# Optimization experiments

Hardware: AMD Instinct MI355X
Metric: run time of the kernel (lower is better)

The kernel has to match this reference:

```python
import math
import jax, jax.numpy as jnp
from jax import lax

D_MODEL = 2048
BATCH = 4
SEQ = 2048
DEPTH = 2

HEAD_DIM = 64
GROUP_WIDTH = D_MODEL // 4
CONV_WIDTH = GROUP_WIDTH
CONV_K = 3
SWA_HEADS = GROUP_WIDTH // HEAD_DIM
SWA_KV_HEADS = max(1, SWA_HEADS // 4)
SWA_GROUP = SWA_HEADS // SWA_KV_HEADS
SWA_WIDTH = SWA_HEADS * HEAD_DIM
SWA_KV_WIDTH = SWA_KV_HEADS * HEAD_DIM
SWA_WINDOW = 128
DIL_HEADS = GROUP_WIDTH // HEAD_DIM
DIL_WIDTH = DIL_HEADS * HEAD_DIM
DIL_PAIRS = ((128, 1), (512, 4), (2048, 16))
RWKV_HEADS = GROUP_WIDTH // HEAD_DIM
RWKV_WIDTH = RWKV_HEADS * HEAD_DIM
DECAY_LORA = 64
ICLR_LORA = 64
VRES_LORA = 32
GATE_LORA = 128
RWKV_IN_WIDTH = 3 * RWKV_WIDTH + DECAY_LORA + ICLR_LORA + GATE_LORA
MIX_WIDTH = CONV_WIDTH + SWA_WIDTH + DIL_WIDTH + RWKV_WIDTH
IN_SPLITS = (CONV_WIDTH, CONV_WIDTH, CONV_WIDTH,
             SWA_WIDTH, SWA_KV_WIDTH, SWA_KV_WIDTH,
             DIL_WIDTH, DIL_WIDTH, DIL_WIDTH,
             RWKV_IN_WIDTH)
IN_WIDTH = sum(IN_SPLITS)
D_FF = 4 * D_MODEL
BLK = 128
NUM_BUCKETS = 32
BUCKET_MAX_DIST = 128
N_ATTN_HEADS = SWA_HEADS + DIL_HEADS
RMS_EPS = 1e-6
LN_X_EPS = 64e-5
NEG = -1e30


def split_cols(t, sizes):
    out, start = [], 0
    for s in sizes:
        out.append(t[..., start:start + s])
        start += s
    return out


def rms_norm(x, g, eps=RMS_EPS):
    xf = x.astype(jnp.float32)
    y = xf * lax.rsqrt(jnp.mean(xf * xf, axis=-1, keepdims=True) + eps)
    return y.astype(x.dtype) * g


def t5_bucket(dist):
    dist = jnp.maximum(dist, 0)
    max_exact = NUM_BUCKETS // 2
    scaled = jnp.log(jnp.maximum(dist, 1).astype(jnp.float32) / max_exact) / math.log(BUCKET_MAX_DIST / max_exact)
    large = max_exact + (scaled * (NUM_BUCKETS - max_exact)).astype(jnp.int32)
    large = jnp.minimum(large, NUM_BUCKETS - 1)
    return jnp.where(dist < max_exact, dist, large)


def block_rel_bias(table_cols, stride):
    dist = BLK + jnp.arange(BLK)[:, None] - jnp.arange(2 * BLK)[None, :]
    bucket = t5_bucket(dist * stride)
    return jnp.transpose(table_cols[bucket].astype(jnp.float32), (2, 0, 1))


def banded_attention(q, k, v, bias, max_dist, sink=None):
    n, hk, g, seq, dh = q.shape
    nb = -(-seq // BLK)
    pad = nb * BLK - seq
    qb = jnp.pad(q, ((0, 0), (0, 0), (0, 0), (0, pad), (0, 0))).reshape(n, hk, g, nb, BLK, dh)

    def windows(t):
        tb = jnp.pad(t, ((0, 0), (0, 0), (BLK, pad), (0, 0))).reshape(n, hk, nb + 1, BLK, dh)
        return jnp.concatenate([tb[:, :, :-1], tb[:, :, 1:]], axis=3)

    kw, vw = windows(k), windows(v)
    s = jnp.einsum('nhgiqd,nhikd->nhgiqk', qb, kw, preferred_element_type=jnp.float32) * (dh ** -0.5)
    s = s + bias[None, :, :, None]
    dist = BLK + jnp.arange(BLK)[:, None] - jnp.arange(2 * BLK)[None, :]
    kpos = (jnp.arange(nb)[:, None] - 1) * BLK + jnp.arange(2 * BLK)[None, :]
    valid = ((dist >= 0) & (dist <= max_dist))[None] & (kpos >= 0)[:, None, :]
    s = jnp.where(valid, s, NEG)
    m = jnp.max(s, axis=-1, keepdims=True)
    if sink is not None:
        sk = sink.astype(jnp.float32)[None, :, :, None, None, None]
        m = jnp.maximum(m, sk)
    p = jnp.exp(s - m)
    den = jnp.sum(p, axis=-1, keepdims=True)
    if sink is not None:
        den = den + jnp.exp(sk - m)
    o = jnp.einsum('nhgiqk,nhikd->nhgiqd', p, vw.astype(jnp.float32)) / den
    lse = (m + jnp.log(den))[..., 0]
    o = o.reshape(n, hk, g, nb * BLK, dh)[:, :, :, :seq].astype(q.dtype)
    lse = lse.reshape(n, hk, g, nb * BLK)[..., :seq]
    return o, lse


def dilate(t, r):
    b, h, s, d = t.shape
    return t.reshape(b, h, s // r, r, d).transpose(0, 3, 1, 2, 4).reshape(b * r, h, s // r, d)


def undilate(t, r):
    br, h, l, d = t.shape
    return t.reshape(br // r, r, h, l, d).transpose(0, 2, 3, 1, 4).reshape(br // r, h, l * r, d)


def short_conv_mixer(gate_b, gate_c, u, conv_w):
    z = gate_c * u
    z = lax.conv_general_dilated(z, conv_w[:, None, :], (1,), [(CONV_K - 1, 0)],
                                 dimension_numbers=('NWC', 'WIO', 'NWC'),
                                 feature_group_count=CONV_WIDTH)
    return gate_b * z


def swa_mixer(q, k, v, q_gain, k_gain, sink, bias):
    bsz, seq, _ = q.shape
    q = rms_norm(q.reshape(bsz, seq, SWA_HEADS, HEAD_DIM), q_gain)
    k = rms_norm(k.reshape(bsz, seq, SWA_KV_HEADS, HEAD_DIM), k_gain)
    v = v.reshape(bsz, seq, SWA_KV_HEADS, HEAD_DIM)
    q = q.transpose(0, 2, 1, 3).reshape(bsz, SWA_KV_HEADS, SWA_GROUP, seq, HEAD_DIM)
    o, _ = banded_attention(q, k.transpose(0, 2, 1, 3), v.transpose(0, 2, 1, 3), bias,
                            SWA_WINDOW - 1, sink.reshape(SWA_KV_HEADS, SWA_GROUP))
    return o.reshape(bsz, SWA_HEADS, seq, HEAD_DIM).transpose(0, 2, 1, 3).reshape(bsz, seq, SWA_WIDTH)


def dilated_mixer(q, k, v, q_gain, k_gain, biases):
    bsz, seq, _ = q.shape
    q = rms_norm(q.reshape(bsz, seq, DIL_HEADS, HEAD_DIM), q_gain).transpose(0, 2, 1, 3)
    k = rms_norm(k.reshape(bsz, seq, DIL_HEADS, HEAD_DIM), k_gain).transpose(0, 2, 1, 3)
    v = v.reshape(bsz, seq, DIL_HEADS, HEAD_DIM).transpose(0, 2, 1, 3)
    outs, lses = [], []
    for (window, r), bias in zip(DIL_PAIRS, biases):
        o, lse = banded_attention(dilate(q, r)[:, :, None], dilate(k, r), dilate(v, r), bias, window // r)
        outs.append(undilate(o[:, :, 0], r))
        lses.append(undilate(lse[:, :, 0, :, None], r))
    wts = jax.nn.softmax(jnp.stack(lses), axis=0)
    o = jnp.sum(wts * jnp.stack(outs).astype(jnp.float32), axis=0).astype(q.dtype)
    return o.transpose(0, 2, 1, 3).reshape(bsz, seq, DIL_WIDTH)


def wkv7_scan(r, w, k, v, a, b):
    bsz, seq, nh, n = r.shape

    def step(state, inp):
        r_t, w_t, k_t, v_t, a_t, b_t = inp
        sa = jnp.einsum('bhvk,bhk->bhv', state, a_t)
        state = (state * w_t[:, :, None, :] + sa[..., None] * b_t[:, :, None, :]
                 + v_t[..., None] * k_t[:, :, None, :])
        return state, jnp.einsum('bhvk,bhk->bhv', state, r_t)

    xs = tuple(jnp.swapaxes(t, 0, 1) for t in (r, w, k, v, a, b))
    state0 = jnp.zeros((bsz, nh, n, n), jnp.float32)
    _, y = lax.scan(step, state0, xs)
    return jnp.swapaxes(y, 0, 1)


def rwkv7_mixer(p, mu, w0, w2, a0, a2, g2, k_k, k_a, r_k, ln_g, ln_b, v_first, vres):
    bsz, seq, _ = p.shape
    prev = jnp.pad(p, ((0, 0), (1, 0), (0, 0)))[:, :seq]
    p = p + (prev - p) * mu
    r, k, v, wd, ad, gd = split_cols(p, (RWKV_WIDTH, RWKV_WIDTH, RWKV_WIDTH, DECAY_LORA, ICLR_LORA, GATE_LORA))
    logw = -jax.nn.softplus(-(w0 + jnp.tanh(wd) @ w2)) - 0.5
    decay = jnp.exp(-jnp.exp(logw.astype(jnp.float32)))
    a = jax.nn.sigmoid(a0 + ad @ a2)
    g = jax.nn.sigmoid(gd) @ g2
    if vres is None:
        v_first = v
    else:
        v0, v1, v2 = vres
        v = v + (v_first - v) * jax.nn.sigmoid(v0 + (v @ v1) @ v2)

    def heads(t):
        return t.reshape(bsz, seq, RWKV_HEADS, HEAD_DIM).astype(jnp.float32)

    kk = heads(k * k_k)
    kk = kk * lax.rsqrt(jnp.maximum(jnp.sum(kk * kk, axis=-1, keepdims=True), 1e-24))
    k = k * (1 + (a - 1) * k_a)
    rh, kh, vh, ah, wh = heads(r), heads(k), heads(v), heads(a), heads(decay)
    y = wkv7_scan(rh, wh, kh, vh, -kk, kk * ah)
    mean = jnp.mean(y, axis=-1, keepdims=True)
    var = jnp.mean(jnp.square(y - mean), axis=-1, keepdims=True)
    y = (y - mean) * lax.rsqrt(var + LN_X_EPS)
    y = y.reshape(bsz, seq, RWKV_WIDTH) * ln_g + ln_b
    bonus = (jnp.sum(rh * kh * r_k.astype(jnp.float32), axis=-1, keepdims=True) * vh).reshape(bsz, seq, RWKV_WIDTH)
    y = (y + bonus).astype(p.dtype) * g
    return y, v_first


def setup_inputs(seed: int = 0) -> dict:
    key = jax.random.key(seed)
    ks = iter(jax.random.split(key, 40))

    def nrm(shape, scale):
        return jax.random.normal(next(ks), shape, jnp.float32) * scale

    def unif(shape, lo, hi):
        return jax.random.uniform(next(ks), shape, jnp.float32, minval=lo, maxval=hi)

    L, W = DEPTH, RWKV_WIDTH
    return {
        'x': nrm((BATCH, SEQ, D_MODEL), 1.0),
        'norm_mix': 1.0 + nrm((L, D_MODEL), 0.02),
        'w_in': nrm((L, D_MODEL, IN_WIDTH), D_MODEL ** -0.5),
        'conv_w': nrm((L, CONV_K, CONV_WIDTH), CONV_K ** -0.5),
        'swa_q_norm': 1.0 + nrm((L, HEAD_DIM), 0.02),
        'swa_k_norm': 1.0 + nrm((L, HEAD_DIM), 0.02),
        'swa_sink': nrm((L, SWA_HEADS), 0.5),
        'dil_q_norm': 1.0 + nrm((L, HEAD_DIM), 0.02),
        'dil_k_norm': 1.0 + nrm((L, HEAD_DIM), 0.02),
        'rwkv_mu': unif((L, RWKV_IN_WIDTH), 0.0, 1.0),
        'decay_w0': unif((L, W), -3.0, 1.0),
        'decay_w2': nrm((L, DECAY_LORA, W), 0.1),
        'iclr_a0': nrm((L, W), 0.1),
        'iclr_a2': nrm((L, ICLR_LORA, W), 0.1),
        'gate_g2': nrm((L, GATE_LORA, W), GATE_LORA ** -0.5),
        'k_k': 0.85 + nrm((L, W), 0.02),
        'k_a': 1.0 + nrm((L, W), 0.02),
        'r_k': nrm((L, RWKV_HEADS, HEAD_DIM), 0.1),
        'ln_x_g': 1.0 + nrm((L, W), 0.02),
        'ln_x_b': nrm((L, W), 0.02),
        'vres_v0': nrm((L - 1, W), 0.1),
        'vres_v1': nrm((L - 1, W, VRES_LORA), W ** -0.5),
        'vres_v2': nrm((L - 1, VRES_LORA, W), 0.1),
        'w_out': nrm((L, MIX_WIDTH, D_MODEL), MIX_WIDTH ** -0.5),
        'norm_ffn': 1.0 + nrm((L, D_MODEL), 0.02),
        'w_up': nrm((L, D_MODEL, D_FF), D_MODEL ** -0.5),
        'w_down': nrm((L, D_FF, D_MODEL), D_FF ** -0.5),
        'rel_bias': nrm((NUM_BUCKETS, N_ATTN_HEADS), 0.3),
    }


def reference(x, norm_mix, w_in, conv_w, swa_q_norm, swa_k_norm, swa_sink, dil_q_norm, dil_k_norm,
              rwkv_mu, decay_w0, decay_w2, iclr_a0, iclr_a2, gate_g2, k_k, k_a, r_k, ln_x_g, ln_x_b,
              vres_v0, vres_v1, vres_v2, w_out, norm_ffn, w_up, w_down, rel_bias):
    swa_bias = block_rel_bias(rel_bias[:, :SWA_HEADS], 1).reshape(SWA_KV_HEADS, SWA_GROUP, BLK, 2 * BLK)
    dil_biases = [block_rel_bias(rel_bias[:, SWA_HEADS:], r)[:, None] for _, r in DIL_PAIRS]
    v_first = None
    for layer in range(DEPTH):
        h = rms_norm(x, norm_mix[layer])
        proj = h @ w_in[layer]
        c_b, c_c, c_u, s_q, s_k, s_v, d_q, d_k, d_v, rw = split_cols(proj, IN_SPLITS)
        y_conv = short_conv_mixer(c_b, c_c, c_u, conv_w[layer])
        y_swa = swa_mixer(s_q, s_k, s_v, swa_q_norm[layer], swa_k_norm[layer], swa_sink[layer], swa_bias)
        y_dil = dilated_mixer(d_q, d_k, d_v, dil_q_norm[layer], dil_k_norm[layer], dil_biases)
        vres = None if layer == 0 else (vres_v0[layer - 1], vres_v1[layer - 1], vres_v2[layer - 1])
        y_rwkv, v_first = rwkv7_mixer(rw, rwkv_mu[layer], decay_w0[layer], decay_w2[layer], iclr_a0[layer],
                                      iclr_a2[layer], gate_g2[layer], k_k[layer], k_a[layer], r_k[layer],
                                      ln_x_g[layer], ln_x_b[layer], v_first, vres)
        x = x + jnp.concatenate([y_conv, y_swa, y_dil, y_rwkv], axis=-1) @ w_out[layer]
        h = rms_norm(x, norm_ffn[layer])
        x = x + jnp.square(jax.nn.relu(h @ w_up[layer])) @ w_down[layer]
    return x
```

## Files before the change

kernel.hip:

```cpp
#include <hip/hip_runtime.h>
#include <cstdio>
#include <cstdint>
#include <cmath>
#ifndef REP_P1
#define REP_P1 1
#define REP_P2 1
#define REP_P3 1
#define REP_P4 1
#endif

constexpr int D_MODEL = 2048, BATCH = 4, SEQ = 2048, DEPTH = 2, HD = 64;
constexpr int M_TOK = BATCH * SEQ;
constexpr int IN_W = 5632, D_FF = 8192;
constexpr int RW_W = 1792;
constexpr int OFF_CB = 0, OFF_CC = 512, OFF_CU = 1024, OFF_SQ = 1536, OFF_SK = 2048, OFF_SV = 2176,
              OFF_DQ = 2304, OFF_DK = 2816, OFF_DV = 3328, OFF_RW = 3840;
constexpr float RMS_EPS = 1e-6f, LN_X_EPS = 64e-5f, NEGF = -1e30f;

typedef unsigned short bf16;
#define GAS __attribute__((address_space(1)))
#define LAS __attribute__((address_space(3)))
typedef unsigned v4u __attribute__((ext_vector_type(4)));
typedef float f32x4 __attribute__((ext_vector_type(4)));
typedef float f32x2 __attribute__((ext_vector_type(2)));
__device__ __forceinline__ unsigned f2bf(float f) { unsigned u = __builtin_bit_cast(unsigned, f); return (u + 0x7fffu + ((u >> 16) & 1u)) >> 16; }
typedef __bf16 bf16n2 __attribute__((ext_vector_type(2)));
__device__ __forceinline__ unsigned pk2(float lo, float hi) { const f32x2 v = {lo, hi}; return __builtin_bit_cast(unsigned, __builtin_convertvector(v, bf16n2)); }
__device__ __forceinline__ float bf2f(unsigned short b) { return __builtin_bit_cast(float, (unsigned)b << 16); }
__device__ __forceinline__ float ldv(const float* p) { return *p; }
__device__ __forceinline__ float ldv(const bf16* p) { return bf2f(*p); }
__device__ __forceinline__ void stv(float* p, float v) { *p = v; }
__device__ __forceinline__ void stv(bf16* p, float v) { *p = (bf16)f2bf(v); }

__device__ __forceinline__ float wave_sum(float v) {
#pragma unroll
    for (int o = 1; o < 64; o <<= 1) v += __shfl_xor(v, o);
    return v;
}
__device__ __forceinline__ float sigmoidf_(float x) { return 1.f / (1.f + expf(-x)); }

__device__ __forceinline__ int t5_bucket(int dist) {
    if (dist < 0) dist = 0;
    if (dist < 16) return dist;
    float scaled = logf((float)dist / 16.f) / logf(8.f);
    int large = 16 + (int)(scaled * 16.f);
    return large < 31 ? large : 31;
}

namespace pg8 {
#define PG8_LAS __attribute__((address_space(3)))
typedef unsigned short bf16_t;
typedef short bf16x8 __attribute__((ext_vector_type(8)));
typedef float f32x4 __attribute__((ext_vector_type(4)));
typedef unsigned u32x4 __attribute__((ext_vector_type(4)));
constexpr int BM = 256, BK = 64, HALF = 128, HTB = HALF * BK * 2  , STAGE_BYTES = 8 * HTB, NXCD = 8, WGM = 8;

__host__ __device__ __forceinline__ int lds_byte(int r, int c) { const int st = (r >> 4) * 2 + (c >> 5), rr = r & 15, cc = c & 31, ob = rr * 64 + cc * 2; return st * 1024 + (ob ^ (((ob >> 9) & 1) << 5)); }
__host__ __device__ __forceinline__ void stage_rc(int b, int& R, int& C) { const int st = b / 1024, sb = b % 1024, swz = sb ^ (((sb >> 9) & 1) << 5); R = (st >> 1) * 16 + swz / 64; C = (st & 1) * 32 + (swz % 64) / 2; }
__host__ __device__ __forceinline__ int perm32(int rho) { const int n = rho >> 4, i = rho & 15; return 8 * (i >> 2) + 4 * n + (i & 3); }

struct Unit { int pm, pn; };
struct Gemm { const bf16_t* A; const bf16_t* Bt; int M, N, K; };

struct StaticOrder {
    int nM, nN, nwg, G, c;
    __host__ __device__ void init(int M, int N, int G_, int c_) { nM = M / BM; nN = N / BM; nwg = nM * nN; G = G_; c = c_; }
    __host__ __device__ bool next(int i, Unit& u) const {
        const long L = (long)i * G + c; if (L >= nwg) return false;
        int wgid = (int)L; { const int q = nwg / NXCD, r = nwg % NXCD, xcd = wgid % NXCD, off = wgid / NXCD; wgid = (xcd < r ? xcd * (q + 1) : r * (q + 1) + (xcd - r) * q) + off; }
        const int nig = WGM * nN, gid = wgid / nig, fm = gid * WGM, gsz = (nM - fm) < WGM ? (nM - fm) : WGM;
        u.pm = fm + ((wgid % nig) % gsz); u.pn = (wgid % nig) / gsz; return true;
    }
    __device__ __forceinline__ void a_ready(const Unit&) const {}
    __device__ __forceinline__ void done(const Unit&) const {}
};

__device__ __forceinline__ unsigned cvt_pk_bf16(float lo, float hi) { return ::pk2(lo, hi); }
typedef float f32x2 __attribute__((ext_vector_type(2)));

template <int ACT  , bool SCALE = true> struct EpiBf16 {
    static constexpr bool PERM = true, AFTER_DRAIN = false;
    bf16_t* O; int ldc; const float* ssp;
    __device__ __forceinline__ void operator()(const f32x4 (&acc)[2][2][4][2], const Unit& u, int wr, int wc, int fr, int fq) const {
        const int row0 = u.pm * BM + wr * 64 + fr, col0 = u.pn * BM + wc * 32 + 8 * fq;
        float rs[2][4];
#pragma unroll
        for (int ai = 0; ai < 2; ++ai)
#pragma unroll
            for (int m = 0; m < 4; ++m) { if (!SCALE) { rs[ai][m] = 1.f; continue; }
                const f32x4* sp = (const f32x4*)(ssp + (size_t)(row0 + ai * HALF + m * 16) * 32 + 8 * fq); const f32x4 a = sp[0], b = sp[1];
                float t = ((a[0] + a[1]) + (a[2] + a[3])) + ((b[0] + b[1]) + (b[2] + b[3]));
                t += __shfl_xor(t, 16); t += __shfl_xor(t, 32);
                const float r = __builtin_amdgcn_rsqf(t * (1.f / 2048.f) + 1e-6f); rs[ai][m] = (ACT == 1) ? r * r : r; }
#pragma unroll
        for (int ai = 0; ai < 2; ++ai)
#pragma unroll
            for (int m = 0; m < 4; ++m) { bf16_t* rowp = O + (size_t)(row0 + ai * HALF + m * 16) * ldc + col0;
#pragma unroll
                for (int bj = 0; bj < 2; ++bj) { f32x4 v0 = acc[ai][bj][m][0], v1 = acc[ai][bj][m][1];
                    if (ACT == 1) { v0 = __builtin_elementwise_max(v0, (f32x4){0.f, 0.f, 0.f, 0.f}); v1 = __builtin_elementwise_max(v1, (f32x4){0.f, 0.f, 0.f, 0.f}); v0 = v0 * v0; v1 = v1 * v1; }
                    if (SCALE) { v0 = v0 * rs[ai][m]; v1 = v1 * rs[ai][m]; }
                    u32x4 w; w.x = cvt_pk_bf16(v0[0], v0[1]); w.y = cvt_pk_bf16(v0[2], v0[3]); w.z = cvt_pk_bf16(v1[0], v1[1]); w.w = cvt_pk_bf16(v1[2], v1[3]);
                    *(u32x4*)(rowp + bj * HALF) = w; } }
    }
};
template <int RMODE, bool WRITEC, bool NORM, bool INSCALE> struct EpiRes {
    static constexpr bool PERM = false, AFTER_DRAIN = false;
    float* C; const float* R; int ldc; bf16_t* HN; const float* gW; float* ssp; const float* ssp_in; const float* gR;
    __device__ __forceinline__ void operator()(const f32x4 (&acc)[2][2][4][2], const Unit& u, int wr, int wc, int fr, int fq) const {
        const int row0 = u.pm * BM + wr * 64 + fr, col0 = u.pn * BM + wc * 32 + 4 * fq;
        f32x4 gv[2][2], gi[2][2];
#pragma unroll
        for (int bj = 0; bj < 2; ++bj)
#pragma unroll
            for (int n = 0; n < 2; ++n) {
                if (NORM) gv[bj][n] = *(const f32x4*)(gW + col0 + bj * HALF + n * 16);
                if (RMODE == 1) { const f32x4 t = *(const f32x4*)(gR + col0 + bj * HALF + n * 16); gi[bj][n] = (f32x4){__builtin_amdgcn_rcpf(t[0]), __builtin_amdgcn_rcpf(t[1]), __builtin_amdgcn_rcpf(t[2]), __builtin_amdgcn_rcpf(t[3])}; } }
#pragma unroll
        for (int ai = 0; ai < 2; ++ai)
#pragma unroll
            for (int m = 0; m < 4; ++m) { const int row = row0 + ai * HALF + m * 16; const size_t off = (size_t)row * ldc + col0; float ssq = 0.f; float sc2 = 1.f;
                if (INSCALE) { const f32x4* sp = (const f32x4*)(ssp_in + (size_t)row * 32 + 8 * fq); const f32x4 a = sp[0], b = sp[1];
                    float t = ((a[0] + a[1]) + (a[2] + a[3])) + ((b[0] + b[1]) + (b[2] + b[3])); t += __shfl_xor(t, 16); t += __shfl_xor(t, 32);
                    const float r = __builtin_amdgcn_rsqf(t * (1.f / 2048.f) + 1e-6f); sc2 = r * r; }
#pragma unroll
                for (int bj = 0; bj < 2; ++bj)
#pragma unroll
                    for (int n = 0; n < 2; ++n) { f32x4 rv;
                        if (RMODE == 0) rv = *(const f32x4*)(R + off + bj * HALF + n * 16);
                        else { const unsigned long long w = *(const unsigned long long*)(HN + off + bj * HALF + n * 16); const unsigned lo = (unsigned)w, hi = (unsigned)(w >> 32);
                            rv = (f32x4){__builtin_bit_cast(float, lo << 16), __builtin_bit_cast(float, lo & 0xffff0000u), __builtin_bit_cast(float, hi << 16), __builtin_bit_cast(float, hi & 0xffff0000u)} * gi[bj][n]; }
                        const f32x4 x = INSCALE ? rv + acc[ai][bj][m][n] * sc2 : rv + acc[ai][bj][m][n];
                        if (WRITEC) *(f32x4*)(C + off + bj * HALF + n * 16) = x;
                        if (NORM) { ssq += (x[0] * x[0] + x[1] * x[1]) + (x[2] * x[2] + x[3] * x[3]); const f32x4 y = x * gv[bj][n];
                            *(unsigned long long*)(HN + off + bj * HALF + n * 16) = (unsigned long long)cvt_pk_bf16(y[0], y[1]) | ((unsigned long long)cvt_pk_bf16(y[2], y[3]) << 32); } }
                if (NORM) { ssq += __shfl_xor(ssq, 16); ssq += __shfl_xor(ssq, 32); if (fq == 0) ssp[(size_t)row * 32 + u.pn * 4 + wc] = ssq; } }
    }
};
template <class Epi, class Sched, bool ALIGN_EPI = false, bool SP2 = false>
__device__ __forceinline__ void gemm_phase(PG8_LAS unsigned char* lds, const Gemm g, const Sched& S, const Epi& E) {
    int tid_o = threadIdx.x; asm volatile("" : "+v"(tid_o));
    const int tid = tid_o, wid = __builtin_amdgcn_readfirstlane(tid >> 6), lane = tid & 63, wr = wid >> 2, wc = wid & 3, fr = lane & 15, fq = lane >> 4;
    const int K = g.K, nt = K / BK;
    unsigned voffA[2], voffB[2];
#pragma unroll
    for (int i = 0; i < 2; ++i) { int R, C; stage_rc(tid * 16 + i * 8192, R, C); const int Rb = Epi::PERM ? ((R & ~31) + perm32(R & 31)) : R;
        voffA[i] = (unsigned)(R * K + C) * 2u; voffB[i] = (unsigned)(Rb * K + C) * 2u; }
    const size_t kstep = (size_t)(BK * 2);
    const size_t hstep = (size_t)HALF * K * 2;
    const size_t tstep = 2 * hstep;
    const unsigned ldsw = (unsigned)wid * 1024u;
    const int aoff = lds_byte(wr * 64 + fr, fq * 8), boff = lds_byte(wc * 32 + fr, fq * 8);
#define PG8_SA(b, h) (((b) * 2 + (h)) * HTB)
#define PG8_SB(b, h) ((4 + (b) * 2 + (h)) * HTB)
#define PG8_STAGE(bufoff, gbase, voff) do { _Pragma("unroll") for (int _i = 0; _i < 2; ++_i) \
        __builtin_amdgcn_global_load_lds((const unsigned*)((const char*)(gbase) + (voff)[_i]), (PG8_LAS unsigned*)(lds + (bufoff) + ldsw + _i * 8192), 16, 0, 0); } while (0)
#define PG8_LDA(dst, b, h) do { _Pragma("unroll") for (int m = 0; m < 4; ++m) _Pragma("unroll") for (int k = 0; k < 2; ++k) dst[m][k] = *(const PG8_LAS bf16x8*)(lds + PG8_SA(b, h) + aoff + m * 2048 + k * 1024); } while (0)
#define PG8_LDB(dst, b, h) do { _Pragma("unroll") for (int n = 0; n < 2; ++n) _Pragma("unroll") for (int k = 0; k < 2; ++k) dst[n][k] = *(const PG8_LAS bf16x8*)(lds + PG8_SB(b, h) + boff + n * 2048 + k * 1024); } while (0)
#define PG8_MMA(ai, bj, At, Bt) do { __builtin_amdgcn_s_setprio(1); _Pragma("unroll") for (int m = 0; m < 4; ++m) _Pragma("unroll") for (int n = 0; n < 2; ++n) _Pragma("unroll") for (int k = 0; k < 2; ++k) \
        acc[ai][bj][m][n] = __builtin_amdgcn_mfma_f32_16x16x32_bf16(Bt[n][k], At[m][k], acc[ai][bj][m][n], 0, 0, 0); __builtin_amdgcn_s_setprio(0); } while (0)
#define PG8_WAIT_V(n) asm volatile("s_waitcnt vmcnt(" #n ")" ::: "memory")
#define PG8_WAIT_L(n) asm volatile("s_waitcnt lgkmcnt(" #n ")" ::: "memory")
#define PG8_BAR __builtin_amdgcn_s_barrier()
#define PG8_SCHED __builtin_amdgcn_sched_barrier(0)
    Unit cur, nxt; int ui = 0;
    if (!S.next(0, cur)) return;
    f32x4 acc[2][2][4][2];
#pragma unroll
    for (int a = 0; a < 2; ++a)
#pragma unroll
        for (int b = 0; b < 2; ++b)
#pragma unroll
            for (int m = 0; m < 4; ++m)
#pragma unroll
                for (int n = 0; n < 2; ++n) acc[a][b][m][n] = (f32x4){0.f, 0.f, 0.f, 0.f};
    bf16x8 At[4][2], B0[2][2], B1[2][2];
    const char* cA = (const char*)g.A + (size_t)cur.pm * tstep; const char* cB = (const char*)g.Bt + (size_t)cur.pn * tstep;
    S.a_ready(cur);
    if constexpr (SP2) {
        PG8_STAGE(PG8_SB(0, 0), cB, voffB); PG8_STAGE(PG8_SB(0, 1), cB + hstep, voffB); PG8_STAGE(PG8_SA(0, 0), cA, voffA); PG8_STAGE(PG8_SA(0, 1), cA + hstep, voffA);
        if (wr == 1) PG8_BAR;
        PG8_WAIT_V(2); PG8_BAR;
        PG8_STAGE(PG8_SB(1, 0), cB + kstep, voffB); PG8_STAGE(PG8_SA(1, 0), cA + kstep, voffA); PG8_STAGE(PG8_SB(1, 1), cB + hstep + kstep, voffB);
        PG8_WAIT_V(6); PG8_BAR;
    } else {
        PG8_STAGE(PG8_SB(0, 0), cB, voffB); PG8_STAGE(PG8_SA(0, 0), cA, voffA); PG8_STAGE(PG8_SB(0, 1), cB + hstep, voffB); PG8_STAGE(PG8_SA(0, 1), cA + hstep, voffA);
        if (wr == 1) PG8_BAR;
        PG8_WAIT_V(4); PG8_BAR;
        PG8_STAGE(PG8_SB(1, 0), cB + kstep, voffB); PG8_STAGE(PG8_SA(1, 0), cA + kstep, voffA); PG8_STAGE(PG8_SB(1, 1), cB + hstep + kstep, voffB);
        PG8_WAIT_V(6); PG8_BAR;
    }
    for (;;) {
        const bool has_next = S.next(ui + 1, nxt);
        const char* nA = has_next ? (const char*)g.A + (size_t)nxt.pm * tstep : cA; const char* nB = has_next ? (const char*)g.Bt + (size_t)nxt.pn * tstep : cB;
        for (int t = 0; t < nt; t += 2) {
            const bool last = (t == nt - 2);
            const char* a1 = cA + (size_t)(t + 1) * kstep;
            const char* a2 = last ? nA : cA + (size_t)(t + 2) * kstep; const char* b2 = last ? nB : cB + (size_t)(t + 2) * kstep;
            const char* a3 = a2 + kstep; const char* b3 = b2 + kstep;
            if (last && has_next) S.a_ready(nxt);
            if constexpr (SP2) {
            PG8_LDB(B0, 0, 0); PG8_LDB(B1, 0, 1); PG8_SCHED; PG8_LDA(At, 0, 0); PG8_STAGE(PG8_SA(1, 1), a1 + hstep, voffA);
            PG8_WAIT_V(8); PG8_WAIT_L(0); PG8_BAR; PG8_MMA(0, 0, At, B0); PG8_MMA(0, 1, At, B1); PG8_BAR; PG8_SCHED;
            PG8_LDA(At, 0, 1); PG8_STAGE(PG8_SB(0, 0), b2, voffB); PG8_STAGE(PG8_SB(0, 1), b2 + hstep, voffB); PG8_STAGE(PG8_SA(0, 0), a2, voffA);
            PG8_WAIT_V(8); PG8_WAIT_L(0); PG8_BAR; PG8_MMA(1, 0, At, B0); PG8_MMA(1, 1, At, B1); PG8_BAR; PG8_SCHED;
            PG8_LDB(B0, 1, 0); PG8_LDB(B1, 1, 1); PG8_SCHED; PG8_LDA(At, 1, 0); PG8_STAGE(PG8_SA(0, 1), a2 + hstep, voffA);
            PG8_WAIT_V(8); PG8_WAIT_L(0); PG8_BAR; PG8_MMA(0, 0, At, B0); PG8_MMA(0, 1, At, B1); PG8_BAR; PG8_SCHED;
            PG8_LDA(At, 1, 1); PG8_STAGE(PG8_SB(1, 0), b3, voffB); PG8_STAGE(PG8_SB(1, 1), b3 + hstep, voffB); PG8_STAGE(PG8_SA(1, 0), a3, voffA);
            PG8_WAIT_V(8); PG8_WAIT_L(0); PG8_BAR; PG8_MMA(1, 0, At, B0); PG8_MMA(1, 1, At, B1); PG8_BAR; PG8_SCHED;
            } else {
            PG8_LDB(B0, 0, 0); PG8_SCHED; PG8_LDA(At, 0, 0); PG8_STAGE(PG8_SA(1, 1), a1 + hstep, voffA);
            PG8_WAIT_L(8); PG8_BAR; PG8_WAIT_L(0); PG8_MMA(0, 0, At, B0); PG8_BAR; PG8_SCHED;
            PG8_LDB(B1, 0, 1); PG8_STAGE(PG8_SB(0, 0), b2, voffB);
            PG8_BAR; PG8_WAIT_L(0); PG8_MMA(0, 1, At, B1); PG8_BAR;
            PG8_LDA(At, 0, 1); PG8_STAGE(PG8_SA(0, 0), a2, voffA);
            PG8_BAR; PG8_WAIT_L(0); PG8_MMA(1, 0, At, B0); PG8_BAR; PG8_SCHED;
            PG8_STAGE(PG8_SB(0, 1), b2 + hstep, voffB);
            PG8_WAIT_V(6); PG8_BAR; PG8_MMA(1, 1, At, B1); PG8_BAR;
            PG8_LDB(B0, 1, 0); PG8_SCHED; PG8_LDA(At, 1, 0); PG8_STAGE(PG8_SA(0, 1), a2 + hstep, voffA);
            PG8_WAIT_L(8); PG8_BAR; PG8_WAIT_L(0); PG8_MMA(0, 0, At, B0); PG8_BAR; PG8_SCHED;
            PG8_LDB(B1, 1, 1); PG8_STAGE(PG8_SB(1, 0), b3, voffB);
            PG8_BAR; PG8_WAIT_L(0); PG8_MMA(0, 1, At, B1); PG8_BAR;
            PG8_LDA(At, 1, 1); PG8_STAGE(PG8_SA(1, 0), a3, voffA);
            PG8_BAR; PG8_WAIT_L(0); PG8_MMA(1, 0, At, B0); PG8_BAR; PG8_SCHED;
            PG8_STAGE(PG8_SB(1, 1), b3 + hstep, voffB);
            PG8_WAIT_V(6); PG8_BAR; PG8_MMA(1, 1, At, B1); PG8_BAR;
            }
        }
        if constexpr (ALIGN_EPI) { if (wr == 0) PG8_BAR; }
        if constexpr (!Epi::AFTER_DRAIN) { E(acc, cur, wr, wc, fr, fq); S.done(cur); }
        if (!has_next) break;
#pragma unroll
        for (int a = 0; a < 2; ++a)
#pragma unroll
            for (int b = 0; b < 2; ++b)
#pragma unroll
                for (int m = 0; m < 4; ++m)
#pragma unroll
                    for (int n = 0; n < 2; ++n) acc[a][b][m][n] = (f32x4){0.f, 0.f, 0.f, 0.f};
        cur = nxt; cA = nA; cB = nB; ++ui;
        if constexpr (ALIGN_EPI) { if (wr == 1) PG8_BAR; }
    }
    PG8_WAIT_V(0);
    if constexpr (!ALIGN_EPI) { if (wr == 0) PG8_BAR; }
    PG8_BAR;
    if constexpr (Epi::AFTER_DRAIN) { E.fused(acc, cur, wr, wc, fr, fq, lds, wid, lane); S.done(cur); }
#undef PG8_SA
#undef PG8_SB
#undef PG8_STAGE
#undef PG8_LDA
#undef PG8_LDB
#undef PG8_MMA
#undef PG8_WAIT_V
#undef PG8_WAIT_L
#undef PG8_BAR
#undef PG8_SCHED
}
}

typedef short bf16x8_t __attribute__((ext_vector_type(8)));
typedef short s16x4_t __attribute__((ext_vector_type(4)));
template <int CTRL> __device__ __forceinline__ float dpp_f(float x) { return __builtin_bit_cast(float, __builtin_amdgcn_mov_dpp(__builtin_bit_cast(int, x), CTRL, 0xF, 0xF, true)); }
__device__ __forceinline__ float allreduce16(float p) {
    p += dpp_f<0xB1>(p);
    p += dpp_f<0x4E>(p);
    p += dpp_f<0x141>(p);
    p += dpp_f<0x140>(p);
    return p;
}
__device__ __forceinline__ float allreduce8(float p) { p += dpp_f<0xB1>(p); p += dpp_f<0x4E>(p); p += dpp_f<0x141>(p); return p; }

constexpr int AT_K = 0, AT_V = 65536, AT_TB = 131072, AT_G = AT_TB + 6400, AT_RB = AT_G + 1024, AT_SK = AT_RB + 2048, AT_END = AT_SK + 32;
constexpr int N_ATT_UNITS = 2048;
__device__ __forceinline__ int k_off(int key, int chunk) { return key * 128 + ((chunk ^ ((key >> 1) & 7)) << 4); }
__device__ __forceinline__ int v_off(int key, int chunk) { return key * 128 + ((chunk ^ (((key >> 1) & 3) << 1)) << 4); }
__device__ __forceinline__ unsigned cvtpk(float lo, float hi) { const f32x2 v = {lo, hi}; return __builtin_bit_cast(unsigned, __builtin_convertvector(v, bf16n2)); }
struct AttU { int type, b, h, r, c, j; };
__device__ __forceinline__ AttU att_decode(int u) {
    AttU a; const int ux = u >> 8, uy = u & 255, jj = uy & 15; a.type = uy >> 6; a.b = ux >> 1; a.h = (ux & 1) * 4 + ((uy >> 4) & 3);
    if (a.type <= 1) { a.r = 1; a.c = 0; a.j = jj; } else if (a.type == 2) { a.r = 4; a.c = jj & 3; a.j = jj >> 2; } else { a.r = 16; a.c = jj; a.j = 0; }
    return a;
}
__device__ __forceinline__ void att_issue(LAS unsigned char* lds, int buf, const AttU& a, const bf16* __restrict__ PROJ, int wave, int lane) {
    const int kcol = a.type == 0 ? OFF_SK + 64 * (a.h >> 2) : OFF_DK + 64 * a.h, vcol = a.type == 0 ? OFF_SV + 64 * (a.h >> 2) : OFF_DV + 64 * a.h;
#pragma unroll
    for (int i = 0; i < 4; ++i) {
        const int key = 8 * (4 * wave + i) + (lane >> 3), cp = lane & 7;
        int li = 128 * (a.j - 1) + key; li = li < 0 ? 0 : li;
        const bf16* rowp = PROJ + ((size_t)a.b * SEQ + a.c + a.r * li) * IN_W;
        __builtin_amdgcn_global_load_lds((const unsigned*)(rowp + kcol + 8 * (cp ^ ((key >> 1) & 7))), (LAS unsigned*)(lds + AT_K + buf * 32768 + (4 * wave + i) * 1024), 16, 0, 0);
        __builtin_amdgcn_global_load_lds((const unsigned*)(rowp + vcol + 8 * (cp ^ (((key >> 1) & 3) << 1))), (LAS unsigned*)(lds + AT_V + buf * 32768 + (4 * wave + i) * 1024), 16, 0, 0);
    }
}
__device__ __forceinline__ void att_loadq(const AttU& a, const bf16* __restrict__ PROJ, int wave, int g, int cc, v4u& q0, v4u& q1) {
    const int qcol = a.type == 0 ? OFF_SQ + 64 * a.h : OFF_DQ + 64 * a.h;
    const bf16* qp = PROJ + ((size_t)a.b * SEQ + a.c + a.r * (128 * a.j + 16 * wave + cc)) * IN_W + qcol + 8 * g;
    q0 = *(const v4u*)qp; q1 = *(const v4u*)(qp + 32);
}
__device__ __forceinline__ void att_normq(LAS unsigned char* lds, const AttU& a, int g, const v4u q0, const v4u q1, bf16x8_t (&qf)[2]) {
    float qv[16]; float ss = 0.f;
#pragma unroll
    for (int e = 0; e < 4; ++e) { qv[2 * e] = __builtin_bit_cast(float, q0[e] << 16); qv[2 * e + 1] = __builtin_bit_cast(float, q0[e] & 0xffff0000u); qv[8 + 2 * e] = __builtin_bit_cast(float, q1[e] << 16); qv[8 + 2 * e + 1] = __builtin_bit_cast(float, q1[e] & 0xffff0000u); }
#pragma unroll
    for (int e = 0; e < 16; ++e) ss += qv[e] * qv[e];
    ss += __shfl_xor(ss, 16); ss += __shfl_xor(ss, 32);
    const float rs = rsqrtf(ss * (1.f / 64.f) + RMS_EPS) * 0.125f;
    const LAS float* qg = (const LAS float*)(lds + AT_G) + (a.type == 0 ? 0 : 128);
    const f32x4 ga = *(const LAS f32x4*)(qg + 8 * g), gb = *(const LAS f32x4*)(qg + 8 * g + 4), gc = *(const LAS f32x4*)(qg + 32 + 8 * g), gd = *(const LAS f32x4*)(qg + 32 + 8 * g + 4);
    v4u x, y;
    x.x = cvtpk(qv[0] * rs * ga.x, qv[1] * rs * ga.y); x.y = cvtpk(qv[2] * rs * ga.z, qv[3] * rs * ga.w); x.z = cvtpk(qv[4] * rs * gb.x, qv[5] * rs * gb.y); x.w = cvtpk(qv[6] * rs * gb.z, qv[7] * rs * gb.w);
    y.x = cvtpk(qv[8] * rs * gc.x, qv[9] * rs * gc.y); y.y = cvtpk(qv[10] * rs * gc.z, qv[11] * rs * gc.w); y.z = cvtpk(qv[12] * rs * gd.x, qv[13] * rs * gd.y); y.w = cvtpk(qv[14] * rs * gd.z, qv[15] * rs * gd.w);
    qf[0] = __builtin_bit_cast(bf16x8_t, x); qf[1] = __builtin_bit_cast(bf16x8_t, y);
}
#define ATT_LBAR asm volatile("s_waitcnt lgkmcnt(0)\n\ts_barrier" ::: "memory")
__device__ __forceinline__ void attn_wg(LAS unsigned char* lds, int v0, int vstride, bool xmap, const bf16* __restrict__ PROJ, const float* __restrict__ qg_swa, const float* __restrict__ kg_swa, const float* __restrict__ sink_swa,
                                        const float* __restrict__ qg_dil, const float* __restrict__ kg_dil, const float* __restrict__ rel_bias, bf16* __restrict__ MIX, bf16* __restrict__ DILO, float* __restrict__ DILL, int tid) {
    if (v0 >= N_ATT_UNITS) return;
    const int wave = __builtin_amdgcn_readfirstlane(tid >> 6), lane = tid & 63, g = lane >> 4, cc = lane & 15;
    if (tid < 256) { const int w = tid >> 6, e = tid & 63; ((LAS float*)(lds + AT_G))[tid] = (w == 0 ? qg_swa : w == 1 ? kg_swa : w == 2 ? qg_dil : kg_dil)[e]; }
    ((LAS float*)(lds + AT_RB))[tid] = rel_bias[tid];
    if (tid < 8) ((LAS float*)(lds + AT_SK))[tid] = sink_swa[tid];
    AttU a = att_decode(xmap ? (v0 & 7) * 256 + (v0 >> 3) : v0);
    att_issue(lds, 0, a, PROJ, wave, lane);
    bf16x8_t qf[2];
    { v4u q0, q1; att_loadq(a, PROJ, wave, g, cc, q0, q1); asm volatile("s_waitcnt vmcnt(0)" ::: "memory"); ATT_LBAR; att_normq(lds, a, g, q0, q1, qf); }
    int buf = 0;
    for (int v = v0; v < N_ATT_UNITS; v += vstride, buf ^= 1) {
        const bool swa = (a.type == 0);
        const int maxd = swa ? 127 : 128, bc = swa ? a.h : 8 + a.h;
        LAS unsigned char* const KB = lds + AT_K + buf * 32768; LAS unsigned char* const VB = lds + AT_V + buf * 32768;
        {
            const int x = tid >> 1, hr = tid & 1;
            v4u kr[4];
#pragma unroll
            for (int ch = 0; ch < 4; ++ch) kr[ch] = *(const LAS v4u*)(KB + k_off(x, 4 * hr + ch));
            float kf[32]; float ss = 0.f;
#pragma unroll
            for (int ch = 0; ch < 4; ++ch)
#pragma unroll
                for (int e = 0; e < 4; ++e) { const unsigned wv = kr[ch][e]; const float lo = __builtin_bit_cast(float, wv << 16), hi = __builtin_bit_cast(float, wv & 0xffff0000u); kf[ch * 8 + 2 * e] = lo; kf[ch * 8 + 2 * e + 1] = hi; ss += lo * lo + hi * hi; }
            ss += __shfl_xor(ss, 1);
            const float rs = rsqrtf(ss * (1.f / 64.f) + RMS_EPS);
            const LAS float* kg = (const LAS float*)(lds + AT_G) + (swa ? 64 : 192);
#pragma unroll
            for (int ch = 0; ch < 4; ++ch) {
                const f32x4 g0 = *(const LAS f32x4*)(kg + 32 * hr + 8 * ch), g1 = *(const LAS f32x4*)(kg + 32 * hr + 8 * ch + 4);
                v4u o; o.x = cvtpk(kf[ch * 8 + 0] * rs * g0.x, kf[ch * 8 + 1] * rs * g0.y); o.y = cvtpk(kf[ch * 8 + 2] * rs * g0.z, kf[ch * 8 + 3] * rs * g0.w);
                o.z = cvtpk(kf[ch * 8 + 4] * rs * g1.x, kf[ch * 8 + 5] * rs * g1.y); o.w = cvtpk(kf[ch * 8 + 6] * rs * g1.z, kf[ch * 8 + 7] * rs * g1.w);
                *(LAS v4u*)(KB + k_off(x, 4 * hr + ch)) = o;
            }
            if (tid < 384) { const int dist = 255 - tid; float val = NEGF; if (dist >= 0 && dist <= maxd) val = ((const LAS float*)(lds + AT_RB))[t5_bucket(dist * a.r) * 16 + bc];
#pragma unroll
                for (int sft = 0; sft < 4; ++sft) if (tid >= sft) ((LAS float*)(lds + AT_TB))[sft * 400 + tid - sft] = val; }
        }
        ATT_LBAR;
        const int vn = v + vstride; const bool more = vn < N_ATT_UNITS;
        AttU an = a; v4u qn0 = (v4u){0u, 0u, 0u, 0u}, qn1 = qn0;
        if (more) { an = att_decode(xmap ? (vn & 7) * 256 + (vn >> 3) : vn); att_issue(lds, buf ^ 1, an, PROJ, wave, lane); att_loadq(an, PROJ, wave, g, cc, qn0, qn1); }
        const int n0 = wave & ~1;
        f32x4 sc[10];
        {
            bf16x8_t kfa[10], kfb[10];
#pragma unroll
            for (int nn = 0; nn < 10; ++nn) { const int key = 16 * (n0 + nn) + cc; kfa[nn] = *(const LAS bf16x8_t*)(KB + k_off(key, g)); kfb[nn] = *(const LAS bf16x8_t*)(KB + k_off(key, g + 4)); }
            __builtin_amdgcn_sched_barrier(0);
#pragma unroll
            for (int nn = 0; nn < 10; ++nn) {
                f32x4 acc = (f32x4){0.f, 0.f, 0.f, 0.f};
                acc = __builtin_amdgcn_mfma_f32_16x16x32_bf16(kfa[nn], qf[0], acc, 0, 0, 0);
                acc = __builtin_amdgcn_mfma_f32_16x16x32_bf16(kfb[nn], qf[1], acc, 0, 0, 0);
                sc[nn] = acc;
            }
        }
        const int ib = 4 * g - 16 * wave - cc + 127;
        const LAS float* tb = (const LAS float*)(lds + AT_TB) + (ib & 3) * 400 + (ib & ~3) + 16 * n0;
        const float sink = swa ? ((const LAS float*)(lds + AT_SK))[a.h] : NEGF;
        f32x4 bv[10];
#pragma unroll
        for (int nn = 0; nn < 10; ++nn) bv[nn] = *(const LAS f32x4*)(tb + 16 * nn);
        float m = NEGF;
#pragma unroll
        for (int nn = 0; nn < 10; ++nn) {
            const int n = n0 + nn;
#pragma unroll
            for (int i = 0; i < 4; ++i) { float sv = sc[nn][i] + bv[nn][i]; if (a.j == 0 && n < 8) sv = NEGF; sc[nn][i] = sv; m = fmaxf(m, sv); }
        }
        m = fmaxf(m, __shfl_xor(m, 16)); m = fmaxf(m, __shfl_xor(m, 32));
        m = fmaxf(m, sink);
        float l = 0.f;
#pragma unroll
        for (int nn = 0; nn < 10; ++nn)
#pragma unroll
            for (int i = 0; i < 4; ++i) { const float pv = __expf(sc[nn][i] - m); sc[nn][i] = pv; l += pv; }
        l += __shfl_xor(l, 16); l += __shfl_xor(l, 32);
        l += __expf(sink - m);
        f32x4 oa[4];
#pragma unroll
        for (int m4 = 0; m4 < 4; ++m4) oa[m4] = (f32x4){0.f, 0.f, 0.f, 0.f};
        const int tq_ = (cc >> 2), tp_ = cc & 3;
#pragma unroll
        for (int pp = 0; pp < 5; ++pp) {
            v4u pw; pw.x = cvtpk(sc[2 * pp][0], sc[2 * pp][1]); pw.y = cvtpk(sc[2 * pp][2], sc[2 * pp][3]); pw.z = cvtpk(sc[2 * pp + 1][0], sc[2 * pp + 1][1]); pw.w = cvtpk(sc[2 * pp + 1][2], sc[2 * pp + 1][3]);
            const bf16x8_t pf = __builtin_bit_cast(bf16x8_t, pw);
            const int kb0 = 16 * (n0 + 2 * pp) + 4 * g + tq_, kb1 = kb0 + 16;
#pragma unroll
            for (int m4 = 0; m4 < 4; ++m4) {
                const s16x4_t lo = __builtin_bit_cast(s16x4_t, __builtin_amdgcn_ds_read_tr16_b64_v4i16((LAS s16x4_t*)(VB + v_off(kb0, 2 * m4 + (tp_ >> 1)) + (tp_ & 1) * 8)));
                const s16x4_t hi = __builtin_bit_cast(s16x4_t, __builtin_amdgcn_ds_read_tr16_b64_v4i16((LAS s16x4_t*)(VB + v_off(kb1, 2 * m4 + (tp_ >> 1)) + (tp_ & 1) * 8)));
                const bf16x8_t vf = (bf16x8_t){lo[0], lo[1], lo[2], lo[3], hi[0], hi[1], hi[2], hi[3]};
                oa[m4] = __builtin_amdgcn_mfma_f32_16x16x32_bf16(vf, pf, oa[m4], 0, 0, 0);
            }
        }
        asm volatile("s_waitcnt vmcnt(0)" ::: "memory");
        bf16x8_t qfn[2] = {qf[0], qf[1]};
        if (more) att_normq(lds, an, g, qn0, qn1, qfn);
        const float inv = 1.f / l;
        const size_t tok = (size_t)a.b * SEQ + a.c + a.r * (128 * a.j + 16 * wave + cc);
#pragma unroll
        for (int m4 = 0; m4 < 4; ++m4) {
            const unsigned w0 = cvtpk(oa[m4][0] * inv, oa[m4][1] * inv), w1 = cvtpk(oa[m4][2] * inv, oa[m4][3] * inv);
            const unsigned long long pk = (unsigned long long)w0 | ((unsigned long long)w1 << 32);
            const int d = 16 * m4 + 4 * g;
            if (swa) *(unsigned long long*)(MIX + tok * D_MODEL + 512 + 64 * a.h + d) = pk;
            else *(unsigned long long*)(DILO + ((size_t)(a.type - 1) * M_TOK + tok) * 512 + 64 * a.h + d) = pk;
        }
        if (!swa && g == 0) DILL[((size_t)(a.type - 1) * M_TOK + tok) * 8 + a.h] = m + __logf(l);
        ATT_LBAR;
        a = an; qf[0] = qfn[0]; qf[1] = qfn[1];
    }
}

__device__ __forceinline__ void unpack8(const v4u w, float (&o)[8]) {
#pragma unroll
    for (int e = 0; e < 4; ++e) { o[2 * e] = __builtin_bit_cast(float, w[e] << 16); o[2 * e + 1] = __builtin_bit_cast(float, w[e] & 0xffff0000u); }
}
__device__ __forceinline__ void unpack4(const unsigned long long w, float (&o)[4]) {
    const unsigned lo = (unsigned)w, hi = (unsigned)(w >> 32);
    o[0] = __builtin_bit_cast(float, lo << 16); o[1] = __builtin_bit_cast(float, lo & 0xffff0000u); o[2] = __builtin_bit_cast(float, hi << 16); o[3] = __builtin_bit_cast(float, hi & 0xffff0000u);
}
__device__ __forceinline__ void post_token(size_t tok, int lane, const float* __restrict__ Yb, const bf16* __restrict__ Gb, const bf16* __restrict__ Vb, const float* __restrict__ SC2, const float* __restrict__ ln_g, const float* __restrict__ ln_b,
                                           const bf16* __restrict__ DILO, const float* __restrict__ DILL, bf16* __restrict__ MIX) {
    const int c8 = 8 * lane, hh = lane >> 3;
    {
        const f32x4 y0 = *(const f32x4*)(Yb + tok * 512 + c8), y1 = *(const f32x4*)(Yb + tok * 512 + c8 + 4);
        float y[8] = {y0.x, y0.y, y0.z, y0.w, y1.x, y1.y, y1.z, y1.w};
        float sm = 0.f;
#pragma unroll
        for (int e = 0; e < 8; ++e) sm += y[e];
        const float mean = allreduce8(sm) * (1.f / 64.f);
        float sq = 0.f;
#pragma unroll
        for (int e = 0; e < 8; ++e) { y[e] -= mean; sq += y[e] * y[e]; }
        const float rstd = rsqrtf(allreduce8(sq) * (1.f / 64.f) + LN_X_EPS);
        float gg[8]; unpack8(*(const v4u*)(Gb + tok * 512 + c8), gg);
        const float bsc = SC2[(tok * 8 + hh) * 4 + 2];
        float vv8[8]; unpack8(*(const v4u*)(Vb + tok * 512 + c8), vv8);
        const f32x4 lg0 = *(const f32x4*)(ln_g + c8), lg1 = *(const f32x4*)(ln_g + c8 + 4), lb0 = *(const f32x4*)(ln_b + c8), lb1 = *(const f32x4*)(ln_b + c8 + 4);
        const float bb[8] = {vv8[0] * bsc, vv8[1] * bsc, vv8[2] * bsc, vv8[3] * bsc, vv8[4] * bsc, vv8[5] * bsc, vv8[6] * bsc, vv8[7] * bsc};
        const float lg[8] = {lg0.x, lg0.y, lg0.z, lg0.w, lg1.x, lg1.y, lg1.z, lg1.w}, lb[8] = {lb0.x, lb0.y, lb0.z, lb0.w, lb1.x, lb1.y, lb1.z, lb1.w};
        float o[8];
#pragma unroll
        for (int e = 0; e < 8; ++e) o[e] = (y[e] * rstd * lg[e] + lb[e] + bb[e]) * gg[e];
        v4u w; w.x = pk2(o[0], o[1]); w.y = pk2(o[2], o[3]); w.z = pk2(o[4], o[5]); w.w = pk2(o[6], o[7]);
        *(v4u*)(MIX + tok * D_MODEL + 1536 + c8) = w;
    }
    {
        const float l0 = DILL[((size_t)0 * M_TOK + tok) * 8 + hh], l1 = DILL[((size_t)1 * M_TOK + tok) * 8 + hh], l2 = DILL[((size_t)2 * M_TOK + tok) * 8 + hh];
        const float mx = fmaxf(l0, fmaxf(l1, l2));
        float w0 = __expf(l0 - mx), w1 = __expf(l1 - mx), w2 = __expf(l2 - mx);
        const float inv = 1.f / (w0 + w1 + w2); w0 *= inv; w1 *= inv; w2 *= inv;
        const v4u a = *(const v4u*)(DILO + ((size_t)0 * M_TOK + tok) * 512 + c8), bq = *(const v4u*)(DILO + ((size_t)1 * M_TOK + tok) * 512 + c8), cq = *(const v4u*)(DILO + ((size_t)2 * M_TOK + tok) * 512 + c8);
        v4u w;
#pragma unroll
        for (int e = 0; e < 4; ++e) {
            const float lo = w0 * __builtin_bit_cast(float, a[e] << 16) + w1 * __builtin_bit_cast(float, bq[e] << 16) + w2 * __builtin_bit_cast(float, cq[e] << 16);
            const float hi = w0 * __builtin_bit_cast(float, a[e] & 0xffff0000u) + w1 * __builtin_bit_cast(float, bq[e] & 0xffff0000u) + w2 * __builtin_bit_cast(float, cq[e] & 0xffff0000u);
            w[e] = pk2(lo, hi);
        }
        *(v4u*)(MIX + tok * D_MODEL + 1024 + c8) = w;
    }
}

constexpr int RC_AT = 0;
constexpr int RC_RT = 2304;
constexpr int RC_BKT = 4608;
constexpr int RC_VT = 9728;
constexpr int RC_GT = 12800;
constexpr int RC_MT = 14080;
constexpr int RC_NT = 14848;
constexpr int RC_GAM = 15872;
constexpr int RC_BYTES = 16128;
constexpr int RG_AT = 0, RG_RT = 2048, RG_BKT = 4096, RG_VT = 8192, RG_GT = 10240, RG_MT = 11264, RG_NT = 11776, RG_GAM = 12800, RG_BYTES = 13056, RC_PIECES = RG_BYTES / 16;
constexpr int CH_NIMG = 4;
constexpr int CH_RING = 8;
__device__ __forceinline__ int chain_dst(int pc) {
    if (pc < RG_RT / 16)  { return RC_AT + (pc >> 3) * 144 + (pc & 7) * 16; }
    if (pc < RG_BKT / 16) { const int q = pc - RG_RT / 16;  return RC_RT + (q >> 3) * 144 + (q & 7) * 16; }
    if (pc < RG_VT / 16)  { const int q = pc - RG_BKT / 16; return RC_BKT + (q >> 2) * 80 + (q & 3) * 16; }
    if (pc < RG_GT / 16)  { const int q = pc - RG_VT / 16;  return RC_VT + (q >> 1) * 48 + (q & 1) * 16; }
    if (pc < RG_MT / 16)  { const int q = pc - RG_GT / 16;  return RC_GT + (q >> 2) * 80 + (q & 3) * 16; }
    if (pc < RG_NT / 16)  { const int q = pc - RG_MT / 16;  return RC_MT + (q >> 1) * 48 + (q & 1) * 16; }
    if (pc < RG_GAM / 16) { return RC_NT + (pc - RG_NT / 16) * 16; }
    return RC_GAM + (pc - RG_GAM / 16) * 16;
}
__device__ __forceinline__ bf16x8_t frag2(const LAS unsigned char* p, int second) {
    const unsigned long long lo = *(const LAS unsigned long long*)p, hi = *(const LAS unsigned long long*)(p + second);
    v4u w; w.x = (unsigned)lo; w.y = (unsigned)(lo >> 32); w.z = (unsigned)hi; w.w = (unsigned)(hi >> 32); return __builtin_bit_cast(bf16x8_t, w);
}
#define CHAIN_LBAR do { asm volatile("" ::: "memory"); __builtin_amdgcn_s_waitcnt(0xC07F); __builtin_amdgcn_s_barrier(); asm volatile("" ::: "memory"); } while (0)
__device__ __forceinline__ void chain_wg(LAS unsigned char* lds, int hb, const unsigned char* __restrict__ REC, float* __restrict__ Yb, int tid) {
    asm volatile("" : "+v"(tid));
    const int b = hb >> 3, h = hb & 7;
    const int wave = __builtin_amdgcn_readfirstlane(tid >> 6), lane = tid & 63, g = lane >> 4, c = lane & 15;
    constexpr int NCK = SEQ / 16;
    const unsigned char* rec0 = REC + ((size_t)(b * NCK) * 8 + h) * RG_BYTES;
    const size_t recstep = (size_t)8 * RG_BYTES;
    if (wave >= 4) {
        const int lt = tid - 256;
        int pg[4], pd[4];
#pragma unroll
        for (int k = 0; k < 4; ++k) { int pc = lt + 256 * k; pc = pc < RC_PIECES ? pc : RC_PIECES - 1; pg[k] = pc * 16; pd[k] = chain_dst(pc); }
        v4u L[CH_RING][4];
#pragma unroll
        for (int s = 0; s < CH_RING; ++s)
#pragma unroll
            for (int k = 0; k < 4; ++k) L[s][k] = *(const v4u*)(rec0 + (size_t)s * recstep + pg[k]);
#pragma unroll
        for (int s = 0; s < 2; ++s) {
#pragma unroll
            for (int k = 0; k < 4; ++k) *(LAS v4u*)(lds + s * RC_BYTES + pd[k]) = L[s][k];
#pragma unroll
            for (int k = 0; k < 4; ++k) L[s][k] = *(const v4u*)(rec0 + (size_t)(CH_RING + s) * recstep + pg[k]);
        }
        if (lt < 16) ((LAS unsigned*)(lds + (lt >> 2) * RC_BYTES + RC_AT + 128))[lt & 3] = 0u;
        CHAIN_LBAR;
#pragma unroll 1
        for (int ck = 0; ck < NCK; ck += CH_RING) {
#pragma unroll
            for (int q = 0; q < CH_RING; ++q) {
                const int cc = ck + q, s = (q + 2) % CH_RING, img = ((q + 2) % CH_NIMG) * RC_BYTES;
#pragma unroll
                for (int k = 0; k < 4; ++k) *(LAS v4u*)(lds + img + pd[k]) = L[s][k];
                const int nx = (cc + 2 + CH_RING < NCK) ? cc + 2 + CH_RING : NCK - 1;
#pragma unroll
                for (int k = 0; k < 4; ++k) L[s][k] = *(const v4u*)(rec0 + (size_t)nx * recstep + pg[k]);
                CHAIN_LBAR;
            }
        }
    } else {
        f32x4 ST[4];
#pragma unroll
        for (int kt = 0; kt < 4; ++kt) ST[kt] = (f32x4){0.f, 0.f, 0.f, 0.f};
        const f32x4 z4 = (f32x4){0.f, 0.f, 0.f, 0.f};
        float* ybase = Yb + (size_t)b * SEQ * 512 + 64 * h + 16 * wave; const int yoff = 4 * g * 512 + c;
        const int oA = RC_AT + c * 144 + g * 8, oR = RC_RT + c * 144 + g * 8, oBK = RC_BKT + c * 80 + g * 8, oG = RC_GT + c * 80 + g * 8;
        const int oM = (g < 2) ? RC_MT + c * 48 + g * 16 : RC_AT + 128, oV16 = RC_VT + (16 * wave + c) * 48 + (g & 1) * 16, oV8 = RC_VT + (16 * wave + c) * 48 + g * 8, oT = RC_NT + c * 64 + g * 16, oGam = RC_GAM + g * 16;
        struct Ops { bf16x8_t aA0, aA1, aR0, aR1, am, bv, ag, abk[4]; f32x4 tt, gm[4]; unsigned long long vfr; };
#define CHAIN_READ(O, in) do { \
            O.aA0 = frag2((in) + oA, 32); O.aA1 = frag2((in) + oA + 64, 32); O.aR0 = frag2((in) + oR, 32); O.aR1 = frag2((in) + oR + 64, 32);     \
            O.am = *(const LAS bf16x8_t*)((in) + oM); O.bv = *(const LAS bf16x8_t*)((in) + oV16);                                                 \
            O.tt = *(const LAS f32x4*)((in) + oT);                                                                                                \
            O.vfr = *(const LAS unsigned long long*)((in) + oV8);                                                                                 \
            _Pragma("unroll") for (int kt = 0; kt < 4; ++kt) { O.abk[kt] = frag2((in) + oBK + kt * 16 * 80, 32); O.gm[kt] = *(const LAS f32x4*)((in) + oGam + kt * 64); }     \
            O.ag = frag2((in) + oG, 32);                                                                                                          \
        } while (0)
        CHAIN_LBAR;
        Ops opA, opB; CHAIN_READ(opA, lds);
        __builtin_amdgcn_s_waitcnt(0xC07F);
#define CHAIN_STEP(cur, nxt, cc, IMGN) do { \
            CHAIN_READ(nxt, lds + (IMGN) * RC_BYTES);                  \
            __builtin_amdgcn_sched_barrier(0); \
              \
            v4u s0, s1; \
            s0.x = cvtpk(ST[0][0], ST[0][1]); s0.y = cvtpk(ST[0][2], ST[0][3]); s0.z = cvtpk(ST[1][0], ST[1][1]); s0.w = cvtpk(ST[1][2], ST[1][3]); \
            s1.x = cvtpk(ST[2][0], ST[2][1]); s1.y = cvtpk(ST[2][2], ST[2][3]); s1.z = cvtpk(ST[3][0], ST[3][1]); s1.w = cvtpk(ST[3][2], ST[3][3]); \
            const bf16x8_t bS0 = __builtin_bit_cast(bf16x8_t, s0), bS1 = __builtin_bit_cast(bf16x8_t, s1); \
              \
            const f32x4 xv = __builtin_amdgcn_mfma_f32_16x16x32_bf16(cur.am, cur.bv, z4, 0, 0, 0), xa = __builtin_amdgcn_mfma_f32_16x16x32_bf16(cur.aA0, bS0, z4, 0, 0, 0), xb = __builtin_amdgcn_mfma_f32_16x16x32_bf16(cur.aA1, bS1, z4, 0, 0, 0); \
            f32x4 xr = __builtin_amdgcn_mfma_f32_16x16x32_bf16(cur.aR0, bS0, z4, 0, 0, 0); \
            xr = __builtin_amdgcn_mfma_f32_16x16x32_bf16(cur.aR1, bS1, xr, 0, 0, 0); \
            const f32x4 x = xa + xb + xv; \
              \
            f32x4 ua = __builtin_amdgcn_mfma_f32_16x16x4f32(cur.tt[0], x[0], z4, 0, 0, 0), ub = __builtin_amdgcn_mfma_f32_16x16x4f32(cur.tt[1], x[1], z4, 0, 0, 0); \
            ua = __builtin_amdgcn_mfma_f32_16x16x4f32(cur.tt[2], x[2], ua, 0, 0, 0); ub = __builtin_amdgcn_mfma_f32_16x16x4f32(cur.tt[3], x[3], ub, 0, 0, 0); \
            const f32x4 u = ua + ub; \
            v4u uvw; uvw.x = cvtpk(u[0], u[1]); uvw.y = cvtpk(u[2], u[3]); uvw.z = (unsigned)cur.vfr; uvw.w = (unsigned)(cur.vfr >> 32);            \
            const bf16x8_t bUV = __builtin_bit_cast(bf16x8_t, uvw); \
              \
            _Pragma("unroll") for (int kt = 0; kt < 4; ++kt) ST[kt] = __builtin_amdgcn_mfma_f32_16x16x32_bf16(cur.abk[kt], bUV, ST[kt] * cur.gm[kt], 0, 0, 0); \
            const f32x4 y = __builtin_amdgcn_mfma_f32_16x16x32_bf16(cur.ag, bUV, xr, 0, 0, 0); \
            { float* yc = ybase + (size_t)(16 * (cc)) * 512; _Pragma("unroll") for (int i = 0; i < 4; ++i) yc[yoff + i * 512] = y[i]; } \
            CHAIN_LBAR; \
        } while (0)
#pragma unroll 1
        for (int cc = 0; cc < NCK; cc += 4) { CHAIN_STEP(opA, opB, cc, 1); CHAIN_STEP(opB, opA, cc + 1, 2); CHAIN_STEP(opA, opB, cc + 2, 3); CHAIN_STEP(opB, opA, cc + 3, 0); }
#undef CHAIN_STEP
#undef CHAIN_READ
    }
    __syncthreads();
}

struct RwkvP { const float *mu, *w0, *w2, *a0, *a2, *g2, *k_k, *k_a, *r_k, *v0, *v1, *v2; const v4u* lora; };
constexpr int PR_XA = 0;
constexpr int PR_VT = 21248;
constexpr int PR_UP = 58112;
constexpr int PR_U = 135168;
constexpr int PD_TA = 0, PD_TR = 2304, PD_TB = 4608, PD_TK = 6912, PD_TV = 9216, PD_TG = 11520, PD_NT = 11776  , PD_WAVE = 12800, PD_STASH = 8 * PD_WAVE;
__device__ __forceinline__ bf16x8_t pack8(const float (&x)[8]) { v4u w; w.x = cvtpk(x[0], x[1]); w.y = cvtpk(x[2], x[3]); w.z = cvtpk(x[4], x[5]); w.w = cvtpk(x[6], x[7]); return __builtin_bit_cast(bf16x8_t, w); }
__device__ __forceinline__ float fsigmoid(float x) { return 1.f / (1.f + __expf(-x)); }

__device__ __forceinline__ void shifted4(const bf16* __restrict__ colp  , int tl0, bool first, const f32x4 mu, float (&out)[4][4]) {
    float rows[5][4];
#pragma unroll
    for (int ii = 0; ii < 5; ++ii) {
        const int tl = tl0 - 1 + ii;
        if (tl < 0 && first) { rows[ii][0] = 0.f; rows[ii][1] = 0.f; rows[ii][2] = 0.f; rows[ii][3] = 0.f; }
        else unpack4(*(const unsigned long long*)(colp + (ptrdiff_t)tl * IN_W), rows[ii]);
    }
#pragma unroll
    for (int i = 0; i < 4; ++i)
#pragma unroll
        for (int e = 0; e < 4; ++e) out[i][e] = rows[i + 1][e] + (rows[i][e] - rows[i + 1][e]) * mu[e];
}

__device__ __forceinline__ void prep_tile(LAS unsigned char* lds, int tt, int tid, const bf16* __restrict__ PROJ, const float* __restrict__ cw, const RwkvP& W, int layer,
                                          float* __restrict__ scanb, float* __restrict__ sc2, float* __restrict__ vfirst, bf16* __restrict__ MIX) {
    unsigned char* recs = (unsigned char*)scanb;
    asm volatile("" : "+v"(tid));
    const int wave = __builtin_amdgcn_readfirstlane(tid >> 6), lane = tid & 63, g = lane >> 4, c = lane & 15, h = wave;
    const int tok0 = tt * 32; const bool first = (tok0 % SEQ) == 0;
    for (int rp_ = 0; rp_ < REP_P1; ++rp_) {
        const int ti = tid >> 4, t = (tok0 + ti) % SEQ;
        const bf16* row = PROJ + (size_t)(tok0 + ti) * IN_W;
        const v4u z4u = (v4u){0u, 0u, 0u, 0u};
        v4u Lb[4], Lc0[4], Lu0[4], Lc1[4], Lu1[4], Lc2[4], Lu2[4];
#pragma unroll
        for (int qq = 0; qq < 4; ++qq) { const int ch8 = ((tid & 15) + 16 * qq) * 8;
            Lb[qq] = *(const v4u*)(row + OFF_CB + ch8); Lc0[qq] = *(const v4u*)(row + OFF_CC + ch8); Lu0[qq] = *(const v4u*)(row + OFF_CU + ch8);
            Lc1[qq] = (t >= 1) ? *(const v4u*)(row - IN_W + OFF_CC + ch8) : z4u; Lu1[qq] = (t >= 1) ? *(const v4u*)(row - IN_W + OFF_CU + ch8) : z4u;
            Lc2[qq] = (t >= 2) ? *(const v4u*)(row - 2 * IN_W + OFF_CC + ch8) : z4u; Lu2[qq] = (t >= 2) ? *(const v4u*)(row - 2 * IN_W + OFF_CU + ch8) : z4u; }
#pragma unroll
        for (int qq = 0; qq < 4; ++qq) {
            const int ch8 = ((tid & 15) + 16 * qq) * 8;
            float cb[8], c0[8], u0[8], c1[8], u1[8], c2[8], u2[8];
            unpack8(Lb[qq], cb); unpack8(Lc0[qq], c0); unpack8(Lu0[qq], u0); unpack8(Lc1[qq], c1); unpack8(Lu1[qq], u1); unpack8(Lc2[qq], c2); unpack8(Lu2[qq], u2);
            float y[8];
#pragma unroll
            for (int e = 0; e < 8; ++e) y[e] = cb[e] * (cw[ch8 + e] * (c2[e] * u2[e]) + cw[512 + ch8 + e] * (c1[e] * u1[e]) + cw[1024 + ch8 + e] * (c0[e] * u0[e]));
            *(v4u*)(MIX + (size_t)(tok0 + ti) * D_MODEL + ch8) = __builtin_bit_cast(v4u, pack8(y));
        }
    }
    {
        const int ti = tid >> 4, cq = tid & 15, t = (tok0 + ti) % SEQ;
        const bf16* rp = PROJ + (size_t)(tok0 + ti) * IN_W + OFF_RW + 1536 + 16 * cq;
        float cur[16], prv[16];
        unpack8(*(const v4u*)rp, *(float(*)[8])&cur[0]); unpack8(*(const v4u*)(rp + 8), *(float(*)[8])&cur[8]);
        if (t > 0) { unpack8(*(const v4u*)(rp - IN_W), *(float(*)[8])&prv[0]); unpack8(*(const v4u*)(rp - IN_W + 8), *(float(*)[8])&prv[8]); }
        else {
#pragma unroll
            for (int e = 0; e < 16; ++e) prv[e] = 0.f; }
        float x[16];
#pragma unroll
        for (int e = 0; e < 16; ++e) x[e] = cur[e] + (prv[e] - cur[e]) * W.mu[1536 + 16 * cq + e];
        if (cq < 4) {
#pragma unroll
            for (int e = 0; e < 16; ++e) x[e] = 1.f - 2.f / (1.f + __expf(2.f * x[e]));
        } else if (cq >= 8) {
#pragma unroll
            for (int e = 0; e < 16; ++e) x[e] = fsigmoid(x[e]); }
        LAS unsigned char* xa = lds + PR_XA + ti * 528 + 16 * cq * 2;
        *(LAS bf16x8_t*)xa = pack8(*(float(*)[8])&x[0]); *(LAS bf16x8_t*)(xa + 16) = pack8(*(float(*)[8])&x[8]);
    }
    __syncthreads();
    const int ch = 64 * h + 4 * c;
    const size_t SB = (size_t)M_TOK * 512;
    f32x4 decr[2][4];
    for (int rp_ = 0; rp_ < REP_P2; ++rp_) {
        f32x4 az[2][4];
#pragma unroll
        for (int mt = 0; mt < 2; ++mt)
#pragma unroll
            for (int nt = 0; nt < 4; ++nt) az[mt][nt] = (f32x4){0.f, 0.f, 0.f, 0.f};
#pragma unroll
        for (int ks = 0; ks < 2; ++ks) {
            f32x4 bw[8];
#pragma unroll
            for (int jx = 0; jx < 8; ++jx) bw[jx] = *(const f32x4*)(W.w2 + (size_t)(32 * ks + 8 * g + jx) * 512 + 64 * h + 4 * c);
            const bf16x8_t af0 = *(const LAS bf16x8_t*)(lds + PR_XA + c * 528 + (32 * ks + 8 * g) * 2), af1 = *(const LAS bf16x8_t*)(lds + PR_XA + (16 + c) * 528 + (32 * ks + 8 * g) * 2);
#pragma unroll
            for (int nt = 0; nt < 4; ++nt) {
                const float col[8] = {bw[0][nt], bw[1][nt], bw[2][nt], bw[3][nt], bw[4][nt], bw[5][nt], bw[6][nt], bw[7][nt]};
                const bf16x8_t bf = pack8(col);
                az[0][nt] = __builtin_amdgcn_mfma_f32_16x16x32_bf16(af0, bf, az[0][nt], 0, 0, 0); az[1][nt] = __builtin_amdgcn_mfma_f32_16x16x32_bf16(af1, bf, az[1][nt], 0, 0, 0);
            }
        }
        const f32x4 w0v = *(const f32x4*)(W.w0 + ch);
#pragma unroll
        for (int mt = 0; mt < 2; ++mt)
#pragma unroll
            for (int i = 0; i < 4; ++i) {
#pragma unroll
                for (int e = 0; e < 4; ++e) decr[mt][i][e] = __expf(-0.60653065971f * fsigmoid(az[mt][e][i] + w0v[e])); }
    }
    f32x4 av[2][4];
    for (int rp_ = 0; rp_ < REP_P3; ++rp_) {
        f32x4 aa[2][4], ag[2][4];
#pragma unroll
        for (int mt = 0; mt < 2; ++mt)
#pragma unroll
            for (int nt = 0; nt < 4; ++nt) { aa[mt][nt] = (f32x4){0.f, 0.f, 0.f, 0.f}; ag[mt][nt] = (f32x4){0.f, 0.f, 0.f, 0.f}; }
#pragma unroll
        for (int half = 0; half < 2; ++half) {
            v4u fr[3][4];
#pragma unroll
            for (int k3 = 0; k3 < 3; ++k3)
#pragma unroll
                for (int nt = 0; nt < 4; ++nt) fr[k3][nt] = W.lora[(((3 * half + k3) * 8 + h) * 4 + nt) * 64 + lane];
#pragma unroll
            for (int k3 = 0; k3 < 3; ++k3) {
                const int ks = 3 * half + k3;
                const bf16x8_t af0 = *(const LAS bf16x8_t*)(lds + PR_XA + c * 528 + (64 + 32 * ks + 8 * g) * 2), af1 = *(const LAS bf16x8_t*)(lds + PR_XA + (16 + c) * 528 + (64 + 32 * ks + 8 * g) * 2);
#pragma unroll
                for (int nt = 0; nt < 4; ++nt) {
                    const bf16x8_t bf = __builtin_bit_cast(bf16x8_t, fr[k3][nt]);
                    if (ks < 2) { aa[0][nt] = __builtin_amdgcn_mfma_f32_16x16x32_bf16(af0, bf, aa[0][nt], 0, 0, 0); aa[1][nt] = __builtin_amdgcn_mfma_f32_16x16x32_bf16(af1, bf, aa[1][nt], 0, 0, 0); }
                    else { ag[0][nt] = __builtin_amdgcn_mfma_f32_16x16x32_bf16(af0, bf, ag[0][nt], 0, 0, 0); ag[1][nt] = __builtin_amdgcn_mfma_f32_16x16x32_bf16(af1, bf, ag[1][nt], 0, 0, 0); }
                }
            }
        }
        const f32x4 a0v = *(const f32x4*)(W.a0 + ch);
#pragma unroll
        for (int mt = 0; mt < 2; ++mt)
#pragma unroll
            for (int i = 0; i < 4; ++i) { f32x4 gv;
#pragma unroll
                for (int e = 0; e < 4; ++e) { gv[e] = ag[mt][e][i]; av[mt][i][e] = fsigmoid(aa[mt][e][i] + a0v[e]); }
                *(unsigned long long*)((bf16*)(scanb + 6 * SB) + (size_t)(tok0 + 16 * mt + 4 * g + i) * 512 + ch) = (unsigned long long)cvtpk(gv[0], gv[1]) | ((unsigned long long)cvtpk(gv[2], gv[3]) << 32); }
    }
    asm volatile("" ::: "memory");
    const bf16* rwp = PROJ + (size_t)tok0 * IN_W + OFF_RW + 64 * h + 4 * c;
    const f32x4 mu_r = *(const f32x4*)(W.mu + 64 * h + 4 * c), mu_k = *(const f32x4*)(W.mu + 512 + 64 * h + 4 * c), mu_v = *(const f32x4*)(W.mu + 1024 + 64 * h + 4 * c);
    f32x4 agt[2][4];
    if (layer > 0) {
        LAS unsigned char* vt = lds + PR_VT + wave * 4608;
#pragma unroll
        for (int mt = 0; mt < 2; ++mt) {
            float vv[4][4];
            shifted4(rwp + 1024, 16 * mt + 4 * g, first, mu_v, vv);
#pragma unroll
            for (int i = 0; i < 4; ++i) *(LAS unsigned long long*)(vt + ((16 * mt + 4 * g + i) * 72 + 4 * c) * 2) = (unsigned long long)cvtpk(vv[i][0], vv[i][1]) | ((unsigned long long)cvtpk(vv[i][2], vv[i][3]) << 32);
        }
        f32x4 au[2][2];
#pragma unroll
        for (int mt = 0; mt < 2; ++mt)
#pragma unroll
            for (int n2 = 0; n2 < 2; ++n2) au[mt][n2] = (f32x4){0.f, 0.f, 0.f, 0.f};
#pragma unroll
        for (int ks = 0; ks < 2; ++ks) {
            const bf16x8_t af0 = *(const LAS bf16x8_t*)(vt + (c * 72 + 32 * ks + 8 * g) * 2), af1 = *(const LAS bf16x8_t*)(vt + ((16 + c) * 72 + 32 * ks + 8 * g) * 2);
#pragma unroll
            for (int n2 = 0; n2 < 2; ++n2) {
                float col[8];
#pragma unroll
                for (int jx = 0; jx < 8; ++jx) col[jx] = W.v1[(size_t)(64 * h + 32 * ks + 8 * g + jx) * 32 + 16 * n2 + c];
                const bf16x8_t bf = pack8(col);
                au[0][n2] = __builtin_amdgcn_mfma_f32_16x16x32_bf16(af0, bf, au[0][n2], 0, 0, 0); au[1][n2] = __builtin_amdgcn_mfma_f32_16x16x32_bf16(af1, bf, au[1][n2], 0, 0, 0);
            }
        }
        LAS float* up = (LAS float*)(lds + PR_UP) + wave * 1056;
#pragma unroll
        for (int mt = 0; mt < 2; ++mt)
#pragma unroll
            for (int n2 = 0; n2 < 2; ++n2)
#pragma unroll
                for (int i = 0; i < 4; ++i) up[(16 * mt + 4 * g + i) * 33 + 16 * n2 + c] = au[mt][n2][i];
        __syncthreads();
#pragma unroll
        for (int o2 = 0; o2 < 2; ++o2) { const int o = tid + 512 * o2, tk = o >> 5, n = o & 31; float sacc = 0.f;
#pragma unroll
            for (int w8 = 0; w8 < 8; ++w8) sacc += ((const LAS float*)(lds + PR_UP))[w8 * 1056 + tk * 33 + n];
            ((LAS float*)(lds + PR_U))[tk * 36 + n] = sacc; }
        __syncthreads();
        f32x4 bw[8];
#pragma unroll
        for (int jx = 0; jx < 8; ++jx) bw[jx] = *(const f32x4*)(W.v2 + (size_t)(8 * g + jx) * 512 + 64 * h + 4 * c);
        bf16x8_t afm[2];
#pragma unroll
        for (int mt = 0; mt < 2; ++mt) { const LAS float* ur = (const LAS float*)(lds + PR_U) + (16 * mt + c) * 36 + 8 * g; float uu[8];
#pragma unroll
            for (int jx = 0; jx < 8; ++jx) uu[jx] = ur[jx];
            afm[mt] = pack8(uu); }
#pragma unroll
        for (int nt = 0; nt < 4; ++nt) {
            const float col[8] = {bw[0][nt], bw[1][nt], bw[2][nt], bw[3][nt], bw[4][nt], bw[5][nt], bw[6][nt], bw[7][nt]};
            const bf16x8_t bf = pack8(col);
            agt[0][nt] = __builtin_amdgcn_mfma_f32_16x16x32_bf16(afm[0], bf, (f32x4){0.f, 0.f, 0.f, 0.f}, 0, 0, 0);
            agt[1][nt] = __builtin_amdgcn_mfma_f32_16x16x32_bf16(afm[1], bf, (f32x4){0.f, 0.f, 0.f, 0.f}, 0, 0, 0);
        }
    }
    __syncthreads();
    LAS unsigned long long* stash_av = (LAS unsigned long long*)(lds + PD_STASH + wave * 4096);
    LAS unsigned long long* stash_gt = (LAS unsigned long long*)(lds + PD_STASH + wave * 4096 + 2048);
#pragma unroll
    for (int i = 0; i < 4; ++i) stash_av[i * 64 + lane] = (unsigned long long)cvtpk(av[1][i][0], av[1][i][1]) | ((unsigned long long)cvtpk(av[1][i][2], av[1][i][3]) << 32);
    if (layer > 0) {
#pragma unroll
        for (int e = 0; e < 4; ++e) stash_gt[e * 64 + lane] = (unsigned long long)cvtpk(agt[1][e][0], agt[1][e][1]) | ((unsigned long long)cvtpk(agt[1][e][2], agt[1][e][3]) << 32); }
    const f32x4 kkv = *(const f32x4*)(W.k_k + ch), kav = *(const f32x4*)(W.k_a + ch), rkv = *(const f32x4*)(W.r_k + ch);
    f32x4 v0v = (f32x4){0.f, 0.f, 0.f, 0.f}; if (layer > 0) v0v = *(const f32x4*)(W.v0 + ch);
    LAS unsigned char* pt = lds + wave * PD_WAVE;
    for (int rp_ = 0; rp_ < REP_P4; ++rp_)
#pragma unroll
    for (int mt = 0; mt < 2; ++mt) {
        asm volatile("" ::: "memory");
        unsigned char* rec = recs + ((size_t)((tok0 + 16 * mt) >> 4) * 8 + h) * RG_BYTES;
        f32x4 avm[4], agm[4];
        if (mt == 0) {
#pragma unroll
            for (int i = 0; i < 4; ++i) { avm[i] = av[0][i]; agm[i] = agt[0][i]; }
        } else {
#pragma unroll
            for (int i = 0; i < 4; ++i) { float t4[4]; unpack4(stash_av[i * 64 + lane], t4); avm[i] = (f32x4){t4[0], t4[1], t4[2], t4[3]};
                if (layer > 0) { unpack4(stash_gt[i * 64 + lane], t4); agm[i] = (f32x4){t4[0], t4[1], t4[2], t4[3]}; } else agm[i] = (f32x4){0.f, 0.f, 0.f, 0.f}; }
        }
        float rr[4][4], kx[4][4], vv[4][4];
        f32x4 gm[4], Eg, Gtot;
        {
#pragma unroll
            for (int i = 0; i < 4; ++i) { const f32x4 d = decr[mt][i];
                gm[i] = (i == 0) ? d : gm[i > 0 ? i - 1 : 0] * d; }
            f32x4 t0, t1, t2, t3;
#pragma unroll
            for (int e = 0; e < 4; ++e) { t0[e] = __shfl(gm[3][e], c); t1[e] = __shfl(gm[3][e], c + 16); t2[e] = __shfl(gm[3][e], c + 32); t3[e] = __shfl(gm[3][e], c + 48); }
            Eg = (g == 0) ? (f32x4){1.f, 1.f, 1.f, 1.f} : (g == 1) ? t0 : (g == 2) ? t0 * t1 : t0 * t1 * t2;
            Gtot = (t0 * t1) * (t2 * t3);
            if (g == 0) { *(f32x4*)(rec + RG_GAM + 16 * c) = Gtot; *(LAS f32x4*)(pt + PD_TG + 16 * c) = Gtot; }
#pragma unroll
            for (int i = 0; i < 4; ++i) gm[i] = gm[i] * Eg;
        }
        asm volatile("" ::: "memory");
        shifted4(rwp, 16 * mt + 4 * g, first, mu_r, rr); shifted4(rwp + 512, 16 * mt + 4 * g, first, mu_k, kx); shifted4(rwp + 1024, 16 * mt + 4 * g, first, mu_v, vv);
#pragma unroll
        for (int i = 0; i < 4; ++i) {
            const size_t o = (size_t)(tok0 + 16 * mt + 4 * g + i) * 512 + ch;
            f32x4 vo, kkq, kmq, ro;
            float ssq = 0.f, bsum = 0.f;
#pragma unroll
            for (int e = 0; e < 4; ++e) {
                ro[e] = rr[i][e];
                kkq[e] = kx[i][e] * kkv[e]; ssq += kkq[e] * kkq[e];
                kmq[e] = kx[i][e] * (1.f + (avm[i][e] - 1.f) * kav[e]);
                bsum += rr[i][e] * kmq[e] * rkv[e];
            }
            if (layer > 0) { float vf[4]; unpack4(*(const unsigned long long*)((const bf16*)vfirst + o), vf);
#pragma unroll
                for (int e = 0; e < 4; ++e) vo[e] = vv[i][e] + (vf[e] - vv[i][e]) * fsigmoid(v0v[e] + agm[e][i]); }
            else { vo = (f32x4){vv[i][0], vv[i][1], vv[i][2], vv[i][3]}; *(unsigned long long*)((bf16*)vfirst + o) = (unsigned long long)cvtpk(vo[0], vo[1]) | ((unsigned long long)cvtpk(vo[2], vo[3]) << 32); }
            ssq = allreduce16(ssq); bsum = allreduce16(bsum);
            const float rn = rsqrtf(fmaxf(ssq, 1e-24f));
            f32x4 an, bn;
#pragma unroll
            for (int e = 0; e < 4; ++e) { const float kn = kkq[e] * rn; an[e] = -kn; bn[e] = kn * avm[i][e]; }
            if (c == 0) *(f32x4*)(sc2 + ((size_t)(tok0 + 16 * mt + 4 * g + i) * 8 + h) * 4) = (f32x4){0.f, 0.f, bsum, 0.f};
            const f32x4 gam = gm[i], gamp = (i == 0) ? Eg : gm[i > 0 ? i - 1 : 0];
            const f32x4 ginv = (f32x4){__builtin_amdgcn_rcpf(gam[0]), __builtin_amdgcn_rcpf(gam[1]), __builtin_amdgcn_rcpf(gam[2]), __builtin_amdgcn_rcpf(gam[3])};
            const f32x4 rt = ro * gam, at = an * gamp, bt = bn * ginv, kt = kmq * ginv;
#define PK4(val) ((unsigned long long)cvtpk((val)[0], (val)[1]) | ((unsigned long long)cvtpk((val)[2], (val)[3]) << 32))
            const unsigned long long pa = PK4(at), pr = PK4(rt), pb = PK4(bt), pk = PK4(kt), pv = PK4(vo);
#undef PK4
            const int trow = (4 * g + i) * 144 + 8 * c;
            const int grow = (4 * g + i) * 128 + 8 * c;
            *(unsigned long long*)(rec + RG_AT + grow) = pa; *(unsigned long long*)(rec + RG_RT + grow) = pr;
            *(LAS unsigned long long*)(pt + PD_TA + trow) = pa; *(LAS unsigned long long*)(pt + PD_TR + trow) = pr; *(LAS unsigned long long*)(pt + PD_TB + trow) = pb;
            *(LAS unsigned long long*)(pt + PD_TK + trow) = pk; *(LAS unsigned long long*)(pt + PD_TV + trow) = pv;
            *(unsigned long long*)((bf16*)(scanb + 5 * SB) + o) = pv;
        }
        {
            f32x4 nN = (f32x4){0.f, 0.f, 0.f, 0.f}, nM = nN, nG1 = nN, nG2 = nN;
#pragma unroll
            for (int ks = 0; ks < 2; ++ks) { const int fo = c * 144 + ks * 64 + g * 16;
                const bf16x8_t fB = *(const LAS bf16x8_t*)(pt + PD_TB + fo), fK = *(const LAS bf16x8_t*)(pt + PD_TK + fo), fA = *(const LAS bf16x8_t*)(pt + PD_TA + fo), fR = *(const LAS bf16x8_t*)(pt + PD_TR + fo);
                nN = __builtin_amdgcn_mfma_f32_16x16x32_bf16(fB, fA, nN, 0, 0, 0); nM = __builtin_amdgcn_mfma_f32_16x16x32_bf16(fK, fA, nM, 0, 0, 0);
                nG1 = __builtin_amdgcn_mfma_f32_16x16x32_bf16(fB, fR, nG1, 0, 0, 0); nG2 = __builtin_amdgcn_mfma_f32_16x16x32_bf16(fK, fR, nG2, 0, 0, 0); }
#pragma unroll
            for (int i = 0; i < 4; ++i) { const int j = 4 * g + i; if (j >= c) { nN[i] = 0.f; nM[i] = 0.f; } if (j > c) { nG1[i] = 0.f; nG2[i] = 0.f; } }
            LAS float* nt = (LAS float*)(pt + PD_NT);
            *(LAS f32x4*)(nt + c * 16 + 4 * g) = nN;
            {
                float tr[16];
#pragma unroll
                for (int t = 0; t < 16; ++t) tr[t] = (t == c) ? 1.f : 0.f;
#pragma unroll
                for (int t = 1; t < 16; ++t) {
#pragma unroll
                    for (int jb = 0; jb * 4 < t; ++jb) { const f32x4 n4 = *(const LAS f32x4*)(nt + t * 16 + jb * 4);
                        tr[t] = fmaf(tr[4 * jb], n4[0], tr[t]); if (4 * jb + 1 < t) tr[t] = fmaf(tr[4 * jb + 1], n4[1], tr[t]); if (4 * jb + 2 < t) tr[t] = fmaf(tr[4 * jb + 2], n4[2], tr[t]); if (4 * jb + 3 < t) tr[t] = fmaf(tr[4 * jb + 3], n4[3], tr[t]); }
                }
                if (g == 0) {
#pragma unroll
                    for (int t = 0; t < 16; ++t) *(float*)(rec + RG_NT + t * 64 + c * 4) = tr[t];
                }
            }
            *(unsigned long long*)(rec + RG_MT + c * 32 + g * 8) = (unsigned long long)cvtpk(nM[0], nM[1]) | ((unsigned long long)cvtpk(nM[2], nM[3]) << 32);
            *(unsigned long long*)(rec + RG_GT + c * 64 + g * 8) = (unsigned long long)cvtpk(nG1[0], nG1[1]) | ((unsigned long long)cvtpk(nG1[2], nG1[3]) << 32);
            *(unsigned long long*)(rec + RG_GT + c * 64 + 32 + g * 8) = (unsigned long long)cvtpk(nG2[0], nG2[1]) | ((unsigned long long)cvtpk(nG2[2], nG2[3]) << 32);
        }
        {
            const int tro = (4 * g + (c >> 2)) * 144 + (c & 3) * 8;
#pragma unroll
            for (int m = 0; m < 4; ++m) {
                const float gch = *(const LAS float*)(pt + PD_TG + (16 * m + c) * 4);
                const unsigned long long tb = __builtin_bit_cast(unsigned long long, __builtin_amdgcn_ds_read_tr16_b64_v4i16((LAS s16x4_t*)(pt + PD_TB + tro + m * 32)));
                const unsigned long long tk = __builtin_bit_cast(unsigned long long, __builtin_amdgcn_ds_read_tr16_b64_v4i16((LAS s16x4_t*)(pt + PD_TK + tro + m * 32)));
                const unsigned long long tv = __builtin_bit_cast(unsigned long long, __builtin_amdgcn_ds_read_tr16_b64_v4i16((LAS s16x4_t*)(pt + PD_TV + tro + m * 32)));
                float fb[4], fk[4]; unpack4(tb, fb); unpack4(tk, fk);
                unsigned char* brow = rec + RG_BKT + (16 * m + c) * 64 + g * 8;
                *(unsigned long long*)brow = (unsigned long long)cvtpk(fb[0] * gch, fb[1] * gch) | ((unsigned long long)cvtpk(fb[2] * gch, fb[3] * gch) << 32);
                *(unsigned long long*)(brow + 32) = (unsigned long long)cvtpk(fk[0] * gch, fk[1] * gch) | ((unsigned long long)cvtpk(fk[2] * gch, fk[3] * gch) << 32);
                *(unsigned long long*)(rec + RG_VT + (16 * m + c) * 32 + g * 8) = tv;
            }
        }
    }
    __syncthreads();
}

typedef GAS unsigned gu32;
#define RLX_AGENT __ATOMIC_RELAXED, __HIP_MEMORY_SCOPE_AGENT
#define XB_TMO      128
#define XB_XCNT(j)  (256  + 64 * (j))
#define XB_XSUB(j)  (1280 + 64 * (j))
#define XB_XGEN(j)  (2304 + 64 * (j))
#define XB_TOP      3328
#define XB_TOPGEN   3392
#define XCD_BAR_WORDS 3456
#define XB_SPIN_CAP (1u << 18)

__device__ __forceinline__ unsigned xb_ld(unsigned* p)              { return __hip_atomic_load(p, __ATOMIC_RELAXED, __HIP_MEMORY_SCOPE_AGENT); }
__device__ __forceinline__ unsigned xb_add(unsigned* p, unsigned v) { return __hip_atomic_fetch_add(p, v, __ATOMIC_RELAXED, __HIP_MEMORY_SCOPE_AGENT); }
__device__ __forceinline__ unsigned xb_xcc_id() { return (unsigned)__builtin_amdgcn_s_getreg((3 << 11) | 20) & 0xFu; }
#define XB_SPIN(cond, bar) do { unsigned _sp = 0; while (cond) { __builtin_amdgcn_s_sleep(1); \
    if ((++_sp & 255u) == 0u) { if (xb_ld(&(bar)[XB_TMO])) break; if (_sp > XB_SPIN_CAP) { atomicAdd(&(bar)[XB_TMO], 1u); break; } } } } while (0)

struct XcdBarrier {
    unsigned* bar; unsigned x;
    volatile LAS unsigned* st;
};

__device__ __forceinline__ XcdBarrier xcd_barrier_post(unsigned* bar, volatile LAS unsigned* st) {
    XcdBarrier b; b.bar = bar; b.x = xb_xcc_id(); b.st = st;
    if (threadIdx.x == 0) (void)xb_add(&bar[XB_XCNT(b.x)], 1u);
    return b;
}
__device__ __forceinline__ void xcd_barrier_complete(unsigned* bar, unsigned x, unsigned& nloc, unsigned& nx) {
    const unsigned G = gridDim.x * gridDim.y * gridDim.z;
    unsigned sum, cnt, mine, sp = 0u;
    for (;;) {
        sum = 0u; cnt = 0u; mine = 0u;
#pragma unroll
        for (unsigned j = 0; j < 16; ++j) { const unsigned c = xb_ld(&bar[XB_XCNT(j)]); sum += c; cnt += (c > 0u) ? 1u : 0u; mine = (j == x) ? c : mine; }
        if (sum == G) break;
        __builtin_amdgcn_s_sleep(1);
        if ((++sp & 255u) == 0u) { if (xb_ld(&bar[XB_TMO])) break; if (sp > XB_SPIN_CAP) { atomicAdd(&bar[XB_TMO], 1u); break; } }
    }
    nloc = mine > 0u ? mine : 1u; nx = cnt > 0u ? cnt : 1u;
}

__device__ __forceinline__ void xcd_barrier(const XcdBarrier& b) {
    asm volatile("s_waitcnt vmcnt(0)" ::: "memory");
    __syncthreads();
    if (threadIdx.x == 0) {
        unsigned* bar = b.bar;
        __builtin_amdgcn_s_waitcnt(0);
        unsigned nloc = b.st[0], nx = b.st[1];
        if (nloc == 0u) { xcd_barrier_complete(bar, b.x, nloc, nx); b.st[0] = nloc; b.st[1] = nx; }
        const unsigned old = xb_add(&bar[XB_XSUB(b.x)], 1u);
        const unsigned gen = old / nloc;
        if (old + 1u == (gen + 1u) * nloc) {
            __builtin_amdgcn_fence(__ATOMIC_RELEASE, "agent");
            asm volatile("s_waitcnt vmcnt(0)" ::: "memory");
            const unsigned og = xb_add(&bar[XB_TOP], 1u);
            const unsigned tg = og / nx;
            if (og + 1u == (tg + 1u) * nx) xb_add(&bar[XB_TOPGEN], 1u);
            else XB_SPIN(xb_ld(&bar[XB_TOPGEN]) == tg, bar);
            __builtin_amdgcn_fence(__ATOMIC_ACQUIRE, "agent");
            xb_add(&bar[XB_XGEN(b.x)], 1u);
            asm volatile("s_waitcnt vmcnt(0)" ::: "memory");
        } else {
            XB_SPIN(xb_ld(&bar[XB_XGEN(b.x)]) == gen, bar);
            __builtin_amdgcn_fence(__ATOMIC_ACQUIRE, "agent");
            asm volatile("s_waitcnt vmcnt(0)" ::: "memory");
        }
    }
    __syncthreads();
}


constexpr int NWAVES = 8;
constexpr size_t MiB = 1u << 20;
constexpr size_t WS_CTL = 0;
constexpr size_t WS_WT = 2 * MiB;
constexpr size_t WT_LAYER = 94 * MiB, WT_IN = 0, WT_OUT = 22 * MiB, WT_UP = 30 * MiB, WT_DOWN = 62 * MiB;
constexpr size_t WS_HN = 192 * MiB;
constexpr size_t WS_VFIRST = 224 * MiB;
constexpr size_t WS_PROJ = 240 * MiB;
constexpr size_t WS_MIX = 328 * MiB;
constexpr size_t WS_SCAN = 360 * MiB;
constexpr size_t WS_H = 240 * MiB;
constexpr size_t OUT_DILO = 0, OUT_DILL = 24 * MiB, OUT_SC2 = 25 * MiB;
constexpr size_t WS_SSPF = 190 * MiB;
constexpr size_t WS_LORA = 191 * MiB;
constexpr size_t WS_SSP = 1 * MiB;
constexpr size_t WS_END = 504 * MiB;
constexpr int N_SCAN_WG = BATCH * 8;
constexpr int LDS_BYTES = 147456;

struct Params { const float* in[28]; float* out; unsigned char* ws; int ph_lo, ph_hi; };

__device__ __forceinline__ void transpose_item(const float* W, int K, int N, bf16* WT, LAS float* scr, int item, int lane) {
    const int nblk = N / 32, kb = item / nblk, nb = item % nblk, k0 = 64 * kb, n0 = 32 * nb;
    const int kr = lane >> 3, nq = lane & 7;
    f32x4 v[8];
#pragma unroll
    for (int i = 0; i < 8; ++i) v[i] = __builtin_nontemporal_load((const f32x4*)(W + (size_t)(k0 + 8 * i + kr) * N + n0 + 4 * nq));
#pragma unroll
    for (int i = 0; i < 8; ++i) { LAS float* d = scr + (8 * i + kr) * 33 + 4 * nq; d[0] = v[i].x; d[1] = v[i].y; d[2] = v[i].z; d[3] = v[i].w; }
    asm volatile("s_waitcnt lgkmcnt(0)" ::: "memory");
    const int c = lane & 7;
#pragma unroll
    for (int j = 0; j < 4; ++j) { const int n = (lane >> 3) + 8 * j; const LAS float* s = scr + (8 * c) * 33 + n;
        v4u o; o.x = pk2(s[0 * 33], s[1 * 33]); o.y = pk2(s[2 * 33], s[3 * 33]); o.z = pk2(s[4 * 33], s[5 * 33]); o.w = pk2(s[6 * 33], s[7 * 33]);
        *(v4u*)(WT + (size_t)(n0 + n) * K + k0 + 8 * c) = o; }
    asm volatile("s_waitcnt lgkmcnt(0)" ::: "memory");
}
__device__ __forceinline__ void row_to_bf16_ssq(const float* xrow, const float* g, bf16* orow, float* ssprow, int lane) {
    const f32x4* xr = (const f32x4*)xrow + lane; const f32x4* gr = (const f32x4*)g + lane;
    f32x4 v[8]; float s = 0.f;
#pragma unroll
    for (int j = 0; j < 8; ++j) { v[j] = xr[64 * j]; s += (v[j].x * v[j].x + v[j].y * v[j].y) + (v[j].z * v[j].z + v[j].w * v[j].w); }
    s = wave_sum(s);
    if (lane < 32) ssprow[lane] = (lane == 0) ? s : 0.f;
    unsigned long long* o8 = (unsigned long long*)orow + lane;
#pragma unroll
    for (int j = 0; j < 8; ++j) { const f32x4 gg = gr[64 * j]; o8[64 * j] = (unsigned long long)pk2(v[j].x * gg.x, v[j].y * gg.y) | ((unsigned long long)pk2(v[j].z * gg.z, v[j].w * gg.w) << 32); }
}

__device__ __forceinline__ void conv_job(const Params& p, unsigned char* ws, int l, int i0, int i1, int wv, int nw, LAS float* scr, int lane) {
    unsigned char* wtl = ws + WS_WT + l * WT_LAYER;
    constexpr int I_OUT = (D_MODEL / 64) * (D_MODEL / 32), I_UP = (D_MODEL / 64) * (D_FF / 32), I_DOWN = (D_FF / 64) * (D_MODEL / 32);
    for (int it = i0 + wv; it < i1; it += nw) {
        int r = it;
        if (r >= I_OUT + I_UP + I_DOWN) { transpose_item(p.in[2] + (size_t)(l + 1) * D_MODEL * IN_W, D_MODEL, IN_W, (bf16*)(ws + WS_WT + (l + 1) * WT_LAYER + WT_IN), scr, r - (I_OUT + I_UP + I_DOWN), lane); continue; }
        if (r < I_OUT) { transpose_item(p.in[23] + (size_t)l * D_MODEL * D_MODEL, D_MODEL, D_MODEL, (bf16*)(wtl + WT_OUT), scr, r, lane); continue; } r -= I_OUT;
        if (r < I_UP) { transpose_item(p.in[25] + (size_t)l * D_MODEL * D_FF, D_MODEL, D_FF, (bf16*)(wtl + WT_UP), scr, r, lane); continue; } r -= I_UP;
        transpose_item(p.in[26] + (size_t)l * D_FF * D_MODEL, D_FF, D_MODEL, (bf16*)(wtl + WT_DOWN), scr, r, lane);
    }
}
constexpr int CJ_TOTAL = (D_MODEL / 64) * (D_MODEL / 32) + (D_MODEL / 64) * (D_FF / 32) + (D_FF / 64) * (D_MODEL / 32);
#ifndef CJ_EARLY
#define CJ_EARLY 6144
#endif
constexpr int GIN_FULL = (M_TOK / 256) * (IN_W / 256) - 2 * 256;

#ifndef DUP_SUB
#define DUP_SUB (-1)
#endif
#ifndef REP_SCAN
#define REP_SCAN 1
#endif
#ifndef REP_ATT
#define REP_ATT 1
#define STAGGER_UP 6
#endif
#ifndef DUP0
#define DUP0 0
#endif
constexpr int PH_PER_LAYER = 7, SLOTS = PH_PER_LAYER + (DUP_SUB >= 0 ? 1 : 0), N_PHASES = 1 + DUP0 + SLOTS * DEPTH;

__global__ void __launch_bounds__(NWAVES * 64, 2) mk_fwd(Params p) {
    extern __shared__ __attribute__((aligned(16))) unsigned char lds_raw[];
    LAS unsigned char* lds = (LAS unsigned char*)lds_raw;
    const int wave = __builtin_amdgcn_readfirstlane((int)threadIdx.x >> 6);
    const int G = gridDim.x, bx = blockIdx.x;
    const int gw = bx * NWAVES + wave, NGW = G * NWAVES;
    unsigned char* ws = p.ws;
    bf16* HN = (bf16*)(ws + WS_HN); bf16* PROJ = (bf16*)(ws + WS_PROJ); bf16* MIX = (bf16*)(ws + WS_MIX); bf16* HB = (bf16*)(ws + WS_H); float* SSP = (float*)(ws + WS_SSP); float* SSPF = (float*)(ws + WS_SSPF);
    volatile LAS unsigned* bst = (volatile LAS unsigned*)(lds + LDS_BYTES - 64);
    if (threadIdx.x < 16) bst[threadIdx.x] = 0u;
    __syncthreads();
    XcdBarrier xbar = xcd_barrier_post((unsigned*)(ws + WS_CTL), bst);
    for (int ph = p.ph_lo; ph < p.ph_hi; ++ph) {
        if (ph > p.ph_lo) xcd_barrier(xbar);
        int tid = threadIdx.x; asm volatile("" : "+v"(tid));
        const int lane = tid & 63;
        if (ph <= DUP0) {
            LAS float* scr = (LAS float*)(lds + wave * 16384);
            constexpr int I_IN = (D_MODEL / 64) * (IN_W / 32);
            for (int it = gw; it < I_IN; it += NGW) transpose_item(p.in[2], D_MODEL, IN_W, (bf16*)(ws + WS_WT + WT_IN), scr, it, lane);
            {
                v4u* FR = (v4u*)(ws + WS_LORA);
                for (int idx = (int)blockIdx.x * (NWAVES * 64) + tid; idx < DEPTH * 6 * 8 * 4 * 64; idx += (int)gridDim.x * (NWAVES * 64)) {
                    const int ln = idx & 63, nt = (idx >> 6) & 3, hh = (idx >> 8) & 7, ks = (idx >> 11) % 6, ll = (idx >> 11) / 6, gg = ln >> 4, cc = ln & 15;
                    const float* Wt = (ks < 2) ? p.in[13] + (size_t)ll * 64 * 512 + (size_t)(32 * ks + 8 * gg) * 512 : p.in[14] + (size_t)ll * 128 * 512 + (size_t)(32 * (ks - 2) + 8 * gg) * 512;
                    float col[8];
#pragma unroll
                    for (int jx = 0; jx < 8; ++jx) col[jx] = Wt[(size_t)jx * 512 + 64 * hh + 4 * cc + nt];
                    FR[idx] = __builtin_bit_cast(v4u, pack8(col));
                }
            }
            for (int m = gw; m < M_TOK; m += NGW) row_to_bf16_ssq(p.in[0] + (size_t)m * D_MODEL, p.in[1], HN + (size_t)m * D_MODEL, SSP + (size_t)m * 32, lane);
            continue;
        }
        const int l = (ph - 1 - DUP0) / SLOTS, slot = (ph - 1 - DUP0) % SLOTS, sub = (DUP_SUB >= 0 && slot > DUP_SUB) ? slot - 1 : slot;
        const unsigned char* wt = ws + WS_WT + l * WT_LAYER;
        if (sub == 0) {
            for (int st_ = 0; st_ < ((bx >> 3) & 3) * STAGGER_UP; ++st_) __builtin_amdgcn_s_sleep(8);
            pg8::Gemm g{HN, (const bf16*)(wt + WT_IN), M_TOK, IN_W, D_MODEL}; pg8::StaticOrder S; S.init(M_TOK, IN_W, G, bx);
            pg8::EpiBf16<0> E{PROJ, IN_W, SSP};
            pg8::gemm_phase<pg8::EpiBf16<0>, pg8::StaticOrder, true, true>(lds, g, S, E);
            if (G == 256 && bx >= GIN_FULL) conv_job(p, ws, l, 0, CJ_EARLY, (bx - GIN_FULL) * NWAVES + wave, (G - GIN_FULL) * NWAVES, (LAS float*)(lds + wave * 16384), lane);
        } else if (sub == 4) {
            pg8::Gemm g{MIX, (const bf16*)(wt + WT_OUT), M_TOK, D_MODEL, D_MODEL}; pg8::StaticOrder S; S.init(M_TOK, D_MODEL, G, bx);
            if (l == 0) { pg8::EpiRes<0, false, true, false> E{nullptr, p.in[0], D_MODEL, HN, p.in[24], SSPF, nullptr, nullptr};
                pg8::gemm_phase<pg8::EpiRes<0, false, true, false>, pg8::StaticOrder, true, true>(lds, g, S, E); }
            else { pg8::EpiRes<1, false, true, false> E{nullptr, nullptr, D_MODEL, HN, p.in[24] + l * D_MODEL, SSPF, nullptr, p.in[1] + l * D_MODEL};
                pg8::gemm_phase<pg8::EpiRes<1, false, true, false>, pg8::StaticOrder, true, true>(lds, g, S, E); }
        } else if (sub == 5) {
            for (int st_ = 0; st_ < ((bx >> 3) & 3) * STAGGER_UP; ++st_) __builtin_amdgcn_s_sleep(8);
            pg8::Gemm g{HN, (const bf16*)(wt + WT_UP), M_TOK, D_FF, D_MODEL}; pg8::StaticOrder S; S.init(M_TOK, D_FF, G, bx);
            pg8::EpiBf16<1, false> E{HB, D_FF, nullptr};
            pg8::gemm_phase<pg8::EpiBf16<1, false>, pg8::StaticOrder, true, true>(lds, g, S, E);
        } else if (sub == 6) {
            pg8::Gemm g{HB, (const bf16*)(wt + WT_DOWN), M_TOK, D_MODEL, D_FF}; pg8::StaticOrder S; S.init(M_TOK, D_MODEL, G, bx);
            if (l + 1 < DEPTH) { pg8::EpiRes<1, false, true, true> E{nullptr, nullptr, D_MODEL, HN, p.in[1] + (l + 1) * D_MODEL, SSP, SSPF, p.in[24] + l * D_MODEL};
                pg8::gemm_phase<pg8::EpiRes<1, false, true, true>, pg8::StaticOrder, true, true>(lds, g, S, E); }
            else { pg8::EpiRes<1, true, false, true> E{p.out, nullptr, D_MODEL, HN, nullptr, nullptr, SSPF, p.in[24] + l * D_MODEL};
                pg8::gemm_phase<pg8::EpiRes<1, true, false, true>, pg8::StaticOrder, true, true>(lds, g, S, E); }
        }
        else if (sub == 1) {
            RwkvP W;
            W.mu = p.in[9] + l * RW_W; W.w0 = p.in[10] + l * 512; W.w2 = p.in[11] + (size_t)l * 64 * 512; W.a0 = p.in[12] + l * 512; W.a2 = p.in[13] + (size_t)l * 64 * 512;
            W.g2 = p.in[14] + (size_t)l * 128 * 512; W.k_k = p.in[15] + l * 512; W.k_a = p.in[16] + l * 512; W.r_k = p.in[17] + l * 512;
            W.v0 = p.in[20]; W.v1 = p.in[21]; W.v2 = p.in[22]; W.lora = (const v4u*)(ws + WS_LORA) + (size_t)l * 6 * 2048;
            for (int tt = bx; tt < M_TOK / 32; tt += G) prep_tile(lds, tt, tid, PROJ, p.in[3] + l * 3 * 512, W, l, (float*)(ws + WS_SCAN), (float*)((unsigned char*)p.out + OUT_SC2), (float*)(ws + WS_VFIRST), MIX);
        }
        else if (sub == 2) {
            float* scanb = (float*)(ws + WS_SCAN); const size_t SB = (size_t)M_TOK * 512;
            if (bx < N_SCAN_WG) for (int rep_ = 0; rep_ < REP_SCAN; ++rep_) chain_wg(lds, bx, (const unsigned char*)scanb, scanb + 8 * SB, tid);
            else for (int pass = 0; pass < 2; ++pass) {
                if ((((bx - N_SCAN_WG) ^ pass) & 1) == 0) {
                    for (int rep_ = 0; rep_ < REP_ATT; ++rep_) attn_wg(lds, bx - N_SCAN_WG, G - N_SCAN_WG, (G - N_SCAN_WG) % 8 == 0, PROJ, p.in[4] + l * 64, p.in[5] + l * 64, p.in[6] + l * 8, p.in[7] + l * 64, p.in[8] + l * 64, p.in[27], MIX, (bf16*)((unsigned char*)p.out + OUT_DILO), (float*)((unsigned char*)p.out + OUT_DILL), tid);
                    __syncthreads();
                } else {
                    conv_job(p, ws, l, (G == 256) ? CJ_EARLY : 0, CJ_TOTAL + ((l + 1 < DEPTH) ? (D_MODEL / 64) * (IN_W / 32) : 0), (bx - N_SCAN_WG) * NWAVES + wave, (G - N_SCAN_WG) * NWAVES, (LAS float*)(lds + wave * 16384), lane);
                    __syncthreads();
                }
            }
        } else if (sub == 3) {
            float* scanb = (float*)(ws + WS_SCAN); const size_t SB = (size_t)M_TOK * 512;
            for (int m = gw; m < M_TOK; m += NGW) post_token((size_t)m, lane, scanb + 8 * SB, (const bf16*)(scanb + 6 * SB), (const bf16*)(scanb + 5 * SB), (const float*)((unsigned char*)p.out + OUT_SC2), p.in[18] + l * 512, p.in[19] + l * 512, (const bf16*)((unsigned char*)p.out + OUT_DILO), (const float*)((unsigned char*)p.out + OUT_DILL), MIX);
        }
    }
}

static void launch_range(const Params& base, int lo, int hi, int grid, hipStream_t stream) {
    Params p = base; p.ph_lo = lo; p.ph_hi = hi;
    if (hi - lo > 1) { void* args[] = {&p}; hipError_t e = hipLaunchCooperativeKernel((void*)mk_fwd, dim3(grid), dim3(NWAVES * 64), args, LDS_BYTES, stream);
        if (e != hipSuccess) fprintf(stderr, "cooperative launch failed: %s (grid %d)\n", hipGetErrorString(e), grid); }
    else hipLaunchKernelGGL(mk_fwd, dim3(grid), dim3(NWAVES * 64), LDS_BYTES, stream, p);
}
extern "C" void kernel_launch(void* const* d_in, const int* in_sizes, int n_in, void* d_out, int out_size, void* d_ws, size_t ws_size, hipStream_t stream) {
    static int grid = 0;
    if (grid == 0) {
        if (ws_size < WS_END || n_in != 28 || out_size != M_TOK * D_MODEL) { fprintf(stderr, "kernel_launch: unexpected sizes (ws %zu)\n", ws_size); grid = -1; return; }
        int dev = 0, cus = 0, per_cu = 0;
        hipGetDevice(&dev); hipDeviceGetAttribute(&cus, hipDeviceAttributeMultiprocessorCount, dev);
        hipFuncSetAttribute((const void*)mk_fwd, hipFuncAttributeMaxDynamicSharedMemorySize, LDS_BYTES);
        hipOccupancyMaxActiveBlocksPerMultiprocessor(&per_cu, (const void*)mk_fwd, NWAVES * 64, LDS_BYTES);
        if (per_cu < 1) { fprintf(stderr, "kernel_launch: occupancy query says %d blocks per CU\n", per_cu); grid = -1; return; }
        grid = cus;
    }
    if (grid < 0) return;
    Params P{};
    for (int i = 0; i < 28; ++i) P.in[i] = (const float*)d_in[i];
    P.out = (float*)d_out; P.ws = (unsigned char*)d_ws;
    hipMemsetAsync((char*)d_ws + WS_CTL, 0, 65536, stream);
    launch_range(P, 0, N_PHASES, grid, stream);
}
```

Before: 1.692 ms.

## Overhaul attention prefetch, GEMM epilogues, barrier reset and scheduling knobs

Rewrites the attention work loop to prefetch Q, K and V for the next unit into LDS through async global-to-LDS loads, and folds the K-norm gain into Q so keys are not renormalised. GEMM epilogues switch to 8-wide vector accesses, gain an L2 prefetch touch of the residual tile, and take cached per-row rms scales from LDS. The grid barrier state moves to a device global that the last block resets, which removes the per-launch memset. Several knobs also change (WGM, CJ_EARLY, STAGGER_UP, LDS size), so many independent ideas land together and LDS pressure rises.

```diff
diff --git a/kernel.hip b/kernel.hip
--- a/kernel.hip
+++ b/kernel.hip
@@ -53,7 +53,7 @@
 typedef short bf16x8 __attribute__((ext_vector_type(8)));
 typedef float f32x4 __attribute__((ext_vector_type(4)));
 typedef unsigned u32x4 __attribute__((ext_vector_type(4)));
-constexpr int BM = 256, BK = 64, HALF = 128, HTB = HALF * BK * 2  , STAGE_BYTES = 8 * HTB, NXCD = 8, WGM = 8;
+constexpr int BM = 256, BK = 64, HALF = 128, HTB = HALF * BK * 2  , STAGE_BYTES = 8 * HTB, NXCD = 8, WGM = 4;
 
 __host__ __device__ __forceinline__ int lds_byte(int r, int c) { const int st = (r >> 4) * 2 + (c >> 5), rr = r & 15, cc = c & 31, ob = rr * 64 + cc * 2; return st * 1024 + (ob ^ (((ob >> 9) & 1) << 5)); }
 __host__ __device__ __forceinline__ void stage_rc(int b, int& R, int& C) { const int st = b / 1024, sb = b % 1024, swz = sb ^ (((sb >> 9) & 1) << 5); R = (st >> 1) * 16 + swz / 64; C = (st & 1) * 32 + (swz % 64) / 2; }
@@ -79,8 +79,9 @@
 typedef float f32x2 __attribute__((ext_vector_type(2)));
 
 template <int ACT  , bool SCALE = true> struct EpiBf16 {
-    static constexpr bool PERM = true, AFTER_DRAIN = false;
+    static constexpr bool PERM = true, AFTER_DRAIN = false, TOUCH = false;
     bf16_t* O; int ldc; const float* ssp;
+    const PG8_LAS float* rs_lds = nullptr; int rs_pm = -1;
     __device__ __forceinline__ void operator()(const f32x4 (&acc)[2][2][4][2], const Unit& u, int wr, int wc, int fr, int fq) const {
         const int row0 = u.pm * BM + wr * 64 + fr, col0 = u.pn * BM + wc * 32 + 8 * fq;
         float rs[2][4];
@@ -88,6 +89,7 @@
         for (int ai = 0; ai < 2; ++ai)
 #pragma unroll
             for (int m = 0; m < 4; ++m) { if (!SCALE) { rs[ai][m] = 1.f; continue; }
+                if (u.pm == rs_pm) { const float r = rs_lds[wr * 64 + fr + ai * HALF + m * 16]; rs[ai][m] = (ACT == 1) ? r * r : r; continue; }
                 const f32x4* sp = (const f32x4*)(ssp + (size_t)(row0 + ai * HALF + m * 16) * 32 + 8 * fq); const f32x4 a = sp[0], b = sp[1];
                 float t = ((a[0] + a[1]) + (a[2] + a[3])) + ((b[0] + b[1]) + (b[2] + b[3]));
                 t += __shfl_xor(t, 16); t += __shfl_xor(t, 32);
@@ -105,17 +107,22 @@
     }
 };
 template <int RMODE, bool WRITEC, bool NORM, bool INSCALE> struct EpiRes {
-    static constexpr bool PERM = false, AFTER_DRAIN = false;
+    static constexpr bool PERM = true, AFTER_DRAIN = false, TOUCH = (RMODE == 1);
     float* C; const float* R; int ldc; bf16_t* HN; const float* gW; float* ssp; const float* ssp_in; const float* gR;
+    __device__ __forceinline__ void touch(const Unit& u, int tid, PG8_LAS unsigned char* dummy) const {
+#pragma unroll
+        for (int k = 0; k < 2; ++k) { const int ln = tid + 512 * k;
+            __builtin_amdgcn_global_load_lds((const unsigned*)(HN + (size_t)(u.pm * BM + (ln >> 2)) * ldc + u.pn * BM + (ln & 3) * 64), (PG8_LAS unsigned*)dummy, 4, 0, 0); }
+    }
     __device__ __forceinline__ void operator()(const f32x4 (&acc)[2][2][4][2], const Unit& u, int wr, int wc, int fr, int fq) const {
-        const int row0 = u.pm * BM + wr * 64 + fr, col0 = u.pn * BM + wc * 32 + 4 * fq;
+        const int row0 = u.pm * BM + wr * 64 + fr, col0 = u.pn * BM + wc * 32 + 8 * fq;
         f32x4 gv[2][2], gi[2][2];
 #pragma unroll
         for (int bj = 0; bj < 2; ++bj)
 #pragma unroll
             for (int n = 0; n < 2; ++n) {
-                if (NORM) gv[bj][n] = *(const f32x4*)(gW + col0 + bj * HALF + n * 16);
-                if (RMODE == 1) { const f32x4 t = *(const f32x4*)(gR + col0 + bj * HALF + n * 16); gi[bj][n] = (f32x4){__builtin_amdgcn_rcpf(t[0]), __builtin_amdgcn_rcpf(t[1]), __builtin_amdgcn_rcpf(t[2]), __builtin_amdgcn_rcpf(t[3])}; } }
+                if (NORM) gv[bj][n] = *(const f32x4*)(gW + col0 + bj * HALF + n * 4);
+                if (RMODE == 1) { const f32x4 t = *(const f32x4*)(gR + col0 + bj * HALF + n * 4); gi[bj][n] = (f32x4){__builtin_amdgcn_rcpf(t[0]), __builtin_amdgcn_rcpf(t[1]), __builtin_amdgcn_rcpf(t[2]), __builtin_amdgcn_rcpf(t[3])}; } }
 #pragma unroll
         for (int ai = 0; ai < 2; ++ai)
 #pragma unroll
@@ -124,16 +131,19 @@
                     float t = ((a[0] + a[1]) + (a[2] + a[3])) + ((b[0] + b[1]) + (b[2] + b[3])); t += __shfl_xor(t, 16); t += __shfl_xor(t, 32);
                     const float r = __builtin_amdgcn_rsqf(t * (1.f / 2048.f) + 1e-6f); sc2 = r * r; }
 #pragma unroll
-                for (int bj = 0; bj < 2; ++bj)
-#pragma unroll
-                    for (int n = 0; n < 2; ++n) { f32x4 rv;
-                        if (RMODE == 0) rv = *(const f32x4*)(R + off + bj * HALF + n * 16);
-                        else { const unsigned long long w = *(const unsigned long long*)(HN + off + bj * HALF + n * 16); const unsigned lo = (unsigned)w, hi = (unsigned)(w >> 32);
-                            rv = (f32x4){__builtin_bit_cast(float, lo << 16), __builtin_bit_cast(float, lo & 0xffff0000u), __builtin_bit_cast(float, hi << 16), __builtin_bit_cast(float, hi & 0xffff0000u)} * gi[bj][n]; }
-                        const f32x4 x = INSCALE ? rv + acc[ai][bj][m][n] * sc2 : rv + acc[ai][bj][m][n];
-                        if (WRITEC) *(f32x4*)(C + off + bj * HALF + n * 16) = x;
-                        if (NORM) { ssq += (x[0] * x[0] + x[1] * x[1]) + (x[2] * x[2] + x[3] * x[3]); const f32x4 y = x * gv[bj][n];
-                            *(unsigned long long*)(HN + off + bj * HALF + n * 16) = (unsigned long long)cvt_pk_bf16(y[0], y[1]) | ((unsigned long long)cvt_pk_bf16(y[2], y[3]) << 32); } }
+                for (int bj = 0; bj < 2; ++bj) { f32x4 rv[2];
+                    if (RMODE == 0) { rv[0] = *(const f32x4*)(R + off + bj * HALF); rv[1] = *(const f32x4*)(R + off + bj * HALF + 4); }
+                    else { const u32x4 w = *(const u32x4*)(HN + off + bj * HALF);
+                        rv[0] = (f32x4){__builtin_bit_cast(float, w.x << 16), __builtin_bit_cast(float, w.x & 0xffff0000u), __builtin_bit_cast(float, w.y << 16), __builtin_bit_cast(float, w.y & 0xffff0000u)} * gi[bj][0];
+                        rv[1] = (f32x4){__builtin_bit_cast(float, w.z << 16), __builtin_bit_cast(float, w.z & 0xffff0000u), __builtin_bit_cast(float, w.w << 16), __builtin_bit_cast(float, w.w & 0xffff0000u)} * gi[bj][1]; }
+                    f32x4 x[2];
+#pragma unroll
+                    for (int n = 0; n < 2; ++n) { x[n] = INSCALE ? rv[n] + acc[ai][bj][m][n] * sc2 : rv[n] + acc[ai][bj][m][n];
+                        if (WRITEC) *(f32x4*)(C + off + bj * HALF + n * 4) = x[n]; }
+                    if (NORM) { ssq += ((x[0][0] * x[0][0] + x[0][1] * x[0][1]) + (x[0][2] * x[0][2] + x[0][3] * x[0][3])) + ((x[1][0] * x[1][0] + x[1][1] * x[1][1]) + (x[1][2] * x[1][2] + x[1][3] * x[1][3]));
+                        const f32x4 y0 = x[0] * gv[bj][0], y1 = x[1] * gv[bj][1];
+                        u32x4 o; o.x = cvt_pk_bf16(y0[0], y0[1]); o.y = cvt_pk_bf16(y0[2], y0[3]); o.z = cvt_pk_bf16(y1[0], y1[1]); o.w = cvt_pk_bf16(y1[2], y1[3]);
+                        *(u32x4*)(HN + off + bj * HALF) = o; } }
                 if (NORM) { ssq += __shfl_xor(ssq, 16); ssq += __shfl_xor(ssq, 32); if (fq == 0) ssp[(size_t)row * 32 + u.pn * 4 + wc] = ssq; } }
     }
 };
@@ -199,6 +209,7 @@
             const char* a2 = last ? nA : cA + (size_t)(t + 2) * kstep; const char* b2 = last ? nB : cB + (size_t)(t + 2) * kstep;
             const char* a3 = a2 + kstep; const char* b3 = b2 + kstep;
             if (last && has_next) S.a_ready(nxt);
+            if constexpr (Epi::TOUCH) { if (t == nt - 4) E.touch(cur, tid, lds + STAGE_BYTES + 2048 + ldsw / 4); }
             if constexpr (SP2) {
             PG8_LDB(B0, 0, 0); PG8_LDB(B1, 0, 1); PG8_SCHED; PG8_LDA(At, 0, 0); PG8_STAGE(PG8_SA(1, 1), a1 + hstep, voffA);
             PG8_WAIT_V(8); PG8_WAIT_L(0); PG8_BAR; PG8_MMA(0, 0, At, B0); PG8_MMA(0, 1, At, B1); PG8_BAR; PG8_SCHED;
@@ -270,7 +281,7 @@
 }
 __device__ __forceinline__ float allreduce8(float p) { p += dpp_f<0xB1>(p); p += dpp_f<0x4E>(p); p += dpp_f<0x141>(p); return p; }
 
-constexpr int AT_K = 0, AT_V = 65536, AT_TB = 131072, AT_G = AT_TB + 6400, AT_RB = AT_G + 1024, AT_SK = AT_RB + 2048, AT_END = AT_SK + 32;
+constexpr int AT_K = 0, AT_V = 65536, AT_Q = 131072, AT_TB = AT_Q + 16384, AT_G = AT_TB + 6400, AT_RB = AT_G + 1024, AT_SK = AT_RB + 2048, AT_RK = AT_SK + 32, AT_END = AT_RK + 1024;
 constexpr int N_ATT_UNITS = 2048;
 __device__ __forceinline__ int k_off(int key, int chunk) { return key * 128 + ((chunk ^ ((key >> 1) & 7)) << 4); }
 __device__ __forceinline__ int v_off(int key, int chunk) { return key * 128 + ((chunk ^ (((key >> 1) & 3) << 1)) << 4); }
@@ -281,30 +292,36 @@
     if (a.type <= 1) { a.r = 1; a.c = 0; a.j = jj; } else if (a.type == 2) { a.r = 4; a.c = jj & 3; a.j = jj >> 2; } else { a.r = 16; a.c = jj; a.j = 0; }
     return a;
 }
-__device__ __forceinline__ void att_issue(LAS unsigned char* lds, int buf, const AttU& a, const bf16* __restrict__ PROJ, int wave, int lane) {
-    const int kcol = a.type == 0 ? OFF_SK + 64 * (a.h >> 2) : OFF_DK + 64 * a.h, vcol = a.type == 0 ? OFF_SV + 64 * (a.h >> 2) : OFF_DV + 64 * a.h;
+__device__ __forceinline__ void att_issue_kv(LAS unsigned char* lds, int which, int buf, const AttU& a, const bf16* __restrict__ PROJ, int wave, int lane) {
+    const int col = which == 0 ? (a.type == 0 ? OFF_SK + 64 * (a.h >> 2) : OFF_DK + 64 * a.h) : (a.type == 0 ? OFF_SV + 64 * (a.h >> 2) : OFF_DV + 64 * a.h);
 #pragma unroll
     for (int i = 0; i < 4; ++i) {
         const int key = 8 * (4 * wave + i) + (lane >> 3), cp = lane & 7;
         int li = 128 * (a.j - 1) + key; li = li < 0 ? 0 : li;
-        const bf16* rowp = PROJ + ((size_t)a.b * SEQ + a.c + a.r * li) * IN_W;
-        __builtin_amdgcn_global_load_lds((const unsigned*)(rowp + kcol + 8 * (cp ^ ((key >> 1) & 7))), (LAS unsigned*)(lds + AT_K + buf * 32768 + (4 * wave + i) * 1024), 16, 0, 0);
-        __builtin_amdgcn_global_load_lds((const unsigned*)(rowp + vcol + 8 * (cp ^ (((key >> 1) & 3) << 1))), (LAS unsigned*)(lds + AT_V + buf * 32768 + (4 * wave + i) * 1024), 16, 0, 0);
-    }
-}
-__device__ __forceinline__ void att_loadq(const AttU& a, const bf16* __restrict__ PROJ, int wave, int g, int cc, v4u& q0, v4u& q1) {
+        const bf16* rowp = PROJ + ((size_t)a.b * SEQ + a.c + a.r * li) * IN_W + col;
+        const int sw = which == 0 ? (cp ^ ((key >> 1) & 7)) : (cp ^ (((key >> 1) & 3) << 1));
+        __builtin_amdgcn_global_load_lds((const unsigned*)(rowp + 8 * sw), (LAS unsigned*)(lds + (which == 0 ? AT_K : AT_V) + buf * 32768 + (4 * wave + i) * 1024), 16, 0, 0);
+    }
+}
+__device__ __forceinline__ void att_issue_q(LAS unsigned char* lds, const AttU& a, const bf16* __restrict__ PROJ, int wave, int lane) {
     const int qcol = a.type == 0 ? OFF_SQ + 64 * a.h : OFF_DQ + 64 * a.h;
-    const bf16* qp = PROJ + ((size_t)a.b * SEQ + a.c + a.r * (128 * a.j + 16 * wave + cc)) * IN_W + qcol + 8 * g;
-    q0 = *(const v4u*)qp; q1 = *(const v4u*)(qp + 32);
-}
-__device__ __forceinline__ void att_normq(LAS unsigned char* lds, const AttU& a, int g, const v4u q0, const v4u q1, bf16x8_t (&qf)[2]) {
+#pragma unroll
+    for (int i = 0; i < 2; ++i) {
+        const int r = 8 * i + (lane >> 3), cp = lane & 7;
+        const bf16* rowp = PROJ + ((size_t)a.b * SEQ + a.c + a.r * (128 * a.j + 16 * wave + r)) * IN_W + qcol;
+        __builtin_amdgcn_global_load_lds((const unsigned*)(rowp + 8 * (cp ^ (r & 7))), (LAS unsigned*)(lds + AT_Q + (2 * wave + i) * 1024), 16, 0, 0);
+    }
+}
+__device__ __forceinline__ void att_normq(LAS unsigned char* lds, const AttU& a, int wave, int g, int cc, bf16x8_t (&qf)[2]) {
+    const LAS unsigned char* qrow = lds + AT_Q + (16 * wave + cc) * 128;
+    const v4u q0 = *(const LAS v4u*)(qrow + ((g ^ (cc & 7)) << 4)), q1 = *(const LAS v4u*)(qrow + (((g + 4) ^ (cc & 7)) << 4));
     float qv[16]; float ss = 0.f;
 #pragma unroll
     for (int e = 0; e < 4; ++e) { qv[2 * e] = __builtin_bit_cast(float, q0[e] << 16); qv[2 * e + 1] = __builtin_bit_cast(float, q0[e] & 0xffff0000u); qv[8 + 2 * e] = __builtin_bit_cast(float, q1[e] << 16); qv[8 + 2 * e + 1] = __builtin_bit_cast(float, q1[e] & 0xffff0000u); }
 #pragma unroll
     for (int e = 0; e < 16; ++e) ss += qv[e] * qv[e];
     ss += __shfl_xor(ss, 16); ss += __shfl_xor(ss, 32);
-    const float rs = rsqrtf(ss * (1.f / 64.f) + RMS_EPS) * 0.125f;
+    const float rs = rsqrtf(ss * (1.f / 64.f) + RMS_EPS) * (0.125f * 1.4426950408889634f);
     const LAS float* qg = (const LAS float*)(lds + AT_G) + (a.type == 0 ? 0 : 128);
     const f32x4 ga = *(const LAS f32x4*)(qg + 8 * g), gb = *(const LAS f32x4*)(qg + 8 * g + 4), gc = *(const LAS f32x4*)(qg + 32 + 8 * g), gd = *(const LAS f32x4*)(qg + 32 + 8 * g + 4);
     v4u x, y;
@@ -314,50 +331,46 @@
 }
 #define ATT_LBAR asm volatile("s_waitcnt lgkmcnt(0)\n\ts_barrier" ::: "memory")
 __device__ __forceinline__ void attn_wg(LAS unsigned char* lds, int v0, int vstride, bool xmap, const bf16* __restrict__ PROJ, const float* __restrict__ qg_swa, const float* __restrict__ kg_swa, const float* __restrict__ sink_swa,
-                                        const float* __restrict__ qg_dil, const float* __restrict__ kg_dil, const float* __restrict__ rel_bias, bf16* __restrict__ MIX, bf16* __restrict__ DILO, float* __restrict__ DILL, int tid) {
+                                        const float* __restrict__ qg_dil, const float* __restrict__ kg_dil, const float* __restrict__ rel_bias, bf16* __restrict__ MIX, bf16* __restrict__ DILO, float* __restrict__ DILL, float* __restrict__ SC2, int tid) {
     if (v0 >= N_ATT_UNITS) return;
     const int wave = __builtin_amdgcn_readfirstlane(tid >> 6), lane = tid & 63, g = lane >> 4, cc = lane & 15;
-    if (tid < 256) { const int w = tid >> 6, e = tid & 63; ((LAS float*)(lds + AT_G))[tid] = (w == 0 ? qg_swa : w == 1 ? kg_swa : w == 2 ? qg_dil : kg_dil)[e]; }
+    const int vlast = v0 + ((N_ATT_UNITS - 1 - v0) / vstride) * vstride;
+#define ATT_UNIT(v) att_decode(xmap ? (((v) < vlast ? (v) : vlast) & 7) * 256 + (((v) < vlast ? (v) : vlast) >> 3) : ((v) < vlast ? (v) : vlast))
+    AttU a = ATT_UNIT(v0), a1 = ATT_UNIT(v0 + vstride);
+    att_issue_kv(lds, 0, 0, a, PROJ, wave, lane); att_issue_q(lds, a, PROJ, wave, lane); att_issue_kv(lds, 1, 0, a, PROJ, wave, lane);
+    att_issue_kv(lds, 0, 1, a1, PROJ, wave, lane); att_issue_kv(lds, 1, 1, a1, PROJ, wave, lane);
+    if (tid < 128) { const int w = tid >> 6, e = tid & 63; ((LAS float*)(lds + AT_G))[128 * w + e] = (w == 0 ? qg_swa[e] * kg_swa[e] : qg_dil[e] * kg_dil[e]); }
     ((LAS float*)(lds + AT_RB))[tid] = rel_bias[tid];
     if (tid < 8) ((LAS float*)(lds + AT_SK))[tid] = sink_swa[tid];
-    AttU a = att_decode(xmap ? (v0 & 7) * 256 + (v0 >> 3) : v0);
-    att_issue(lds, 0, a, PROJ, wave, lane);
-    bf16x8_t qf[2];
-    { v4u q0, q1; att_loadq(a, PROJ, wave, g, cc, q0, q1); asm volatile("s_waitcnt vmcnt(0)" ::: "memory"); ATT_LBAR; att_normq(lds, a, g, q0, q1, qf); }
+    ATT_LBAR;
     int buf = 0;
-    for (int v = v0; v < N_ATT_UNITS; v += vstride, buf ^= 1) {
+    for (int v = v0, it = 0; v < N_ATT_UNITS; v += vstride, buf ^= 1, ++it) {
         const bool swa = (a.type == 0);
         const int maxd = swa ? 127 : 128, bc = swa ? a.h : 8 + a.h;
         LAS unsigned char* const KB = lds + AT_K + buf * 32768; LAS unsigned char* const VB = lds + AT_V + buf * 32768;
+        if (it == 0) asm volatile("s_waitcnt vmcnt(0)" ::: "memory"); else asm volatile("s_waitcnt vmcnt(13)" ::: "memory");
+        bf16x8_t qf[2];
+        att_normq(lds, a, wave, g, cc, qf);
         {
-            const int x = tid >> 1, hr = tid & 1;
-            v4u kr[4];
-#pragma unroll
-            for (int ch = 0; ch < 4; ++ch) kr[ch] = *(const LAS v4u*)(KB + k_off(x, 4 * hr + ch));
-            float kf[32]; float ss = 0.f;
-#pragma unroll
-            for (int ch = 0; ch < 4; ++ch)
-#pragma unroll
-                for (int e = 0; e < 4; ++e) { const unsigned wv = kr[ch][e]; const float lo = __builtin_bit_cast(float, wv << 16), hi = __builtin_bit_cast(float, wv & 0xffff0000u); kf[ch * 8 + 2 * e] = lo; kf[ch * 8 + 2 * e + 1] = hi; ss += lo * lo + hi * hi; }
-            ss += __shfl_xor(ss, 1);
-            const float rs = rsqrtf(ss * (1.f / 64.f) + RMS_EPS);
-            const LAS float* kg = (const LAS float*)(lds + AT_G) + (swa ? 64 : 192);
-#pragma unroll
-            for (int ch = 0; ch < 4; ++ch) {
-                const f32x4 g0 = *(const LAS f32x4*)(kg + 32 * hr + 8 * ch), g1 = *(const LAS f32x4*)(kg + 32 * hr + 8 * ch + 4);
-                v4u o; o.x = cvtpk(kf[ch * 8 + 0] * rs * g0.x, kf[ch * 8 + 1] * rs * g0.y); o.y = cvtpk(kf[ch * 8 + 2] * rs * g0.z, kf[ch * 8 + 3] * rs * g0.w);
-                o.z = cvtpk(kf[ch * 8 + 4] * rs * g1.x, kf[ch * 8 + 5] * rs * g1.y); o.w = cvtpk(kf[ch * 8 + 6] * rs * g1.z, kf[ch * 8 + 7] * rs * g1.w);
-                *(LAS v4u*)(KB + k_off(x, 4 * hr + ch)) = o;
-            }
-            if (tid < 384) { const int dist = 255 - tid; float val = NEGF; if (dist >= 0 && dist <= maxd) val = ((const LAS float*)(lds + AT_RB))[t5_bucket(dist * a.r) * 16 + bc];
+#pragma unroll
+            for (int tt = 0; tt < 2; ++tt) {
+                const int key = 32 * wave + 16 * tt + cc;
+                const bf16x8_t k0 = *(const LAS bf16x8_t*)(KB + k_off(key, g)), k1 = *(const LAS bf16x8_t*)(KB + k_off(key, g + 4));
+                f32x4 d = __builtin_amdgcn_mfma_f32_16x16x32_bf16(k0, k0, (f32x4){0.f, 0.f, 0.f, 0.f}, 0, 0, 0);
+                d = __builtin_amdgcn_mfma_f32_16x16x32_bf16(k1, k1, d, 0, 0, 0);
+                const int di = cc & 3;
+                const float ss = di == 0 ? d[0] : di == 1 ? d[1] : di == 2 ? d[2] : d[3];
+                if ((cc >> 2) == g) ((LAS float*)(lds + AT_RK))[key] = rsqrtf(ss * (1.f / 64.f) + RMS_EPS);
+            }
+            if (tid < 384) { const int dist = 255 - tid; float val = NEGF; if (dist >= 0 && dist <= maxd) val = 1.4426950408889634f * ((const LAS float*)(lds + AT_RB))[t5_bucket(dist * a.r) * 16 + bc];
 #pragma unroll
                 for (int sft = 0; sft < 4; ++sft) if (tid >= sft) ((LAS float*)(lds + AT_TB))[sft * 400 + tid - sft] = val; }
         }
         ATT_LBAR;
-        const int vn = v + vstride; const bool more = vn < N_ATT_UNITS;
-        AttU an = a; v4u qn0 = (v4u){0u, 0u, 0u, 0u}, qn1 = qn0;
-        if (more) { an = att_decode(xmap ? (vn & 7) * 256 + (vn >> 3) : vn); att_issue(lds, buf ^ 1, an, PROJ, wave, lane); att_loadq(an, PROJ, wave, g, cc, qn0, qn1); }
+        const AttU an = ATT_UNIT(v + vstride), an2 = ATT_UNIT(v + 2 * vstride);
+        att_issue_q(lds, an, PROJ, wave, lane);
         const int n0 = wave & ~1;
+        const int nlo = (a.j == 0 && n0 < 8) ? 8 - n0 : 0;
         f32x4 sc[10];
         {
             bf16x8_t kfa[10], kfb[10];
@@ -367,23 +380,27 @@
 #pragma unroll
             for (int nn = 0; nn < 10; ++nn) {
                 f32x4 acc = (f32x4){0.f, 0.f, 0.f, 0.f};
-                acc = __builtin_amdgcn_mfma_f32_16x16x32_bf16(kfa[nn], qf[0], acc, 0, 0, 0);
-                acc = __builtin_amdgcn_mfma_f32_16x16x32_bf16(kfb[nn], qf[1], acc, 0, 0, 0);
+                if (nn >= nlo) {
+                    acc = __builtin_amdgcn_mfma_f32_16x16x32_bf16(kfa[nn], qf[0], acc, 0, 0, 0);
+                    acc = __builtin_amdgcn_mfma_f32_16x16x32_bf16(kfb[nn], qf[1], acc, 0, 0, 0);
+                }
                 sc[nn] = acc;
             }
         }
+        asm volatile("s_waitcnt vmcnt(17)" ::: "memory");
+        ATT_LBAR;
+        att_issue_kv(lds, 0, buf, an2, PROJ, wave, lane);
         const int ib = 4 * g - 16 * wave - cc + 127;
         const LAS float* tb = (const LAS float*)(lds + AT_TB) + (ib & 3) * 400 + (ib & ~3) + 16 * n0;
-        const float sink = swa ? ((const LAS float*)(lds + AT_SK))[a.h] : NEGF;
-        f32x4 bv[10];
-#pragma unroll
-        for (int nn = 0; nn < 10; ++nn) bv[nn] = *(const LAS f32x4*)(tb + 16 * nn);
+        const float sink = swa ? 1.4426950408889634f * ((const LAS float*)(lds + AT_SK))[a.h] : NEGF;
+        const LAS float* rkp = (const LAS float*)(lds + AT_RK) + 16 * n0 + 4 * g;
         float m = NEGF;
 #pragma unroll
         for (int nn = 0; nn < 10; ++nn) {
-            const int n = n0 + nn;
-#pragma unroll
-            for (int i = 0; i < 4; ++i) { float sv = sc[nn][i] + bv[nn][i]; if (a.j == 0 && n < 8) sv = NEGF; sc[nn][i] = sv; m = fmaxf(m, sv); }
+            if (nn < nlo) sc[nn] = (f32x4){NEGF, NEGF, NEGF, NEGF};
+            else { const f32x4 bv = *(const LAS f32x4*)(tb + 16 * nn), rk = *(const LAS f32x4*)(rkp + 16 * nn);
+#pragma unroll
+                for (int i = 0; i < 4; ++i) { const float sv = fmaf(sc[nn][i], rk[i], bv[i]); sc[nn][i] = sv; m = fmaxf(m, sv); } }
         }
         m = fmaxf(m, __shfl_xor(m, 16)); m = fmaxf(m, __shfl_xor(m, 32));
         m = fmaxf(m, sink);
@@ -391,15 +408,15 @@
 #pragma unroll
         for (int nn = 0; nn < 10; ++nn)
 #pragma unroll
-            for (int i = 0; i < 4; ++i) { const float pv = __expf(sc[nn][i] - m); sc[nn][i] = pv; l += pv; }
+            for (int i = 0; i < 4; ++i) { const float pv = __builtin_amdgcn_exp2f(sc[nn][i] - m); sc[nn][i] = pv; l += pv; }
         l += __shfl_xor(l, 16); l += __shfl_xor(l, 32);
-        l += __expf(sink - m);
+        l += __builtin_amdgcn_exp2f(sink - m);
         f32x4 oa[4];
 #pragma unroll
         for (int m4 = 0; m4 < 4; ++m4) oa[m4] = (f32x4){0.f, 0.f, 0.f, 0.f};
         const int tq_ = (cc >> 2), tp_ = cc & 3;
 #pragma unroll
-        for (int pp = 0; pp < 5; ++pp) {
+        for (int pp = 0; pp < 5; ++pp) if (2 * pp >= nlo) {
             v4u pw; pw.x = cvtpk(sc[2 * pp][0], sc[2 * pp][1]); pw.y = cvtpk(sc[2 * pp][2], sc[2 * pp][3]); pw.z = cvtpk(sc[2 * pp + 1][0], sc[2 * pp + 1][1]); pw.w = cvtpk(sc[2 * pp + 1][2], sc[2 * pp + 1][3]);
             const bf16x8_t pf = __builtin_bit_cast(bf16x8_t, pw);
             const int kb0 = 16 * (n0 + 2 * pp) + 4 * g + tq_, kb1 = kb0 + 16;
@@ -411,23 +428,23 @@
                 oa[m4] = __builtin_amdgcn_mfma_f32_16x16x32_bf16(vf, pf, oa[m4], 0, 0, 0);
             }
         }
-        asm volatile("s_waitcnt vmcnt(0)" ::: "memory");
-        bf16x8_t qfn[2] = {qf[0], qf[1]};
-        if (more) att_normq(lds, an, g, qn0, qn1, qfn);
         const float inv = 1.f / l;
         const size_t tok = (size_t)a.b * SEQ + a.c + a.r * (128 * a.j + 16 * wave + cc);
+        bf16* const orow = swa ? MIX + tok * D_MODEL + 512 + 64 * a.h : DILO + ((size_t)(a.type - 1) * M_TOK + tok) * 512 + 64 * a.h;
 #pragma unroll
         for (int m4 = 0; m4 < 4; ++m4) {
             const unsigned w0 = cvtpk(oa[m4][0] * inv, oa[m4][1] * inv), w1 = cvtpk(oa[m4][2] * inv, oa[m4][3] * inv);
-            const unsigned long long pk = (unsigned long long)w0 | ((unsigned long long)w1 << 32);
-            const int d = 16 * m4 + 4 * g;
-            if (swa) *(unsigned long long*)(MIX + tok * D_MODEL + 512 + 64 * a.h + d) = pk;
-            else *(unsigned long long*)(DILO + ((size_t)(a.type - 1) * M_TOK + tok) * 512 + 64 * a.h + d) = pk;
-        }
-        if (!swa && g == 0) DILL[((size_t)(a.type - 1) * M_TOK + tok) * 8 + a.h] = m + __logf(l);
+            *(unsigned long long*)(orow + 16 * m4 + 4 * g) = (unsigned long long)w0 | ((unsigned long long)w1 << 32);
+        }
+        float* const lrow = swa ? SC2 + (tok * 8 + a.h) * 4 + 3 : DILL + ((size_t)(a.type - 1) * M_TOK + tok) * 8 + a.h;
+        if (g == 0) *lrow = (m + __log2f(l)) * 0.6931471805599453f;
         ATT_LBAR;
-        a = an; qf[0] = qfn[0]; qf[1] = qfn[1];
-    }
+        att_issue_kv(lds, 1, buf, an2, PROJ, wave, lane);
+        a = an;
+    }
+#undef ATT_UNIT
+    asm volatile("s_waitcnt vmcnt(0)" ::: "memory");
+    __syncthreads();
 }
 
 __device__ __forceinline__ void unpack8(const v4u w, float (&o)[8]) {
@@ -493,19 +510,16 @@
 constexpr int RG_AT = 0, RG_RT = 2048, RG_BKT = 4096, RG_VT = 8192, RG_GT = 10240, RG_MT = 11264, RG_NT = 11776, RG_GAM = 12800, RG_BYTES = 13056, RC_PIECES = RG_BYTES / 16;
 constexpr int CH_NIMG = 4;
 constexpr int CH_RING = 8;
-__device__ __forceinline__ int chain_dst(int pc) {
-    if (pc < RG_RT / 16)  { return RC_AT + (pc >> 3) * 144 + (pc & 7) * 16; }
-    if (pc < RG_BKT / 16) { const int q = pc - RG_RT / 16;  return RC_RT + (q >> 3) * 144 + (q & 7) * 16; }
-    if (pc < RG_VT / 16)  { const int q = pc - RG_BKT / 16; return RC_BKT + (q >> 2) * 80 + (q & 3) * 16; }
-    if (pc < RG_GT / 16)  { const int q = pc - RG_VT / 16;  return RC_VT + (q >> 1) * 48 + (q & 1) * 16; }
-    if (pc < RG_MT / 16)  { const int q = pc - RG_GT / 16;  return RC_GT + (q >> 2) * 80 + (q & 3) * 16; }
-    if (pc < RG_NT / 16)  { const int q = pc - RG_MT / 16;  return RC_MT + (q >> 1) * 48 + (q & 1) * 16; }
-    if (pc < RG_GAM / 16) { return RC_NT + (pc - RG_NT / 16) * 16; }
-    return RC_GAM + (pc - RG_GAM / 16) * 16;
-}
-__device__ __forceinline__ bf16x8_t frag2(const LAS unsigned char* p, int second) {
-    const unsigned long long lo = *(const LAS unsigned long long*)p, hi = *(const LAS unsigned long long*)(p + second);
-    v4u w; w.x = (unsigned)lo; w.y = (unsigned)(lo >> 32); w.z = (unsigned)hi; w.w = (unsigned)(hi >> 32); return __builtin_bit_cast(bf16x8_t, w);
+__device__ __forceinline__ void chain_dst(int pc, int& dA, int& dB) {
+    if (pc < RG_BKT / 16) {
+        const int rt = pc >= RG_RT / 16, pp = pc - rt * (RG_RT / 16), q = pp & 7;
+        dA = (rt ? RC_RT : RC_AT) + (pp >> 3) * 144 + (q >> 2) * 64 + (2 * (q & 1)) * 16 + ((q >> 1) & 1) * 8; dB = dA + 16; return; }
+    if (pc < RG_VT / 16)  { const int q = pc - RG_BKT / 16; dA = RC_BKT + (q >> 2) * 80 + (2 * (q & 1)) * 16 + ((q >> 1) & 1) * 8; dB = dA + 16; return; }
+    if (pc < RG_GT / 16)  { const int q = pc - RG_VT / 16;  dA = RC_VT + (q >> 1) * 48 + (q & 1) * 16; dB = dA + 8; return; }
+    if (pc < RG_MT / 16)  { const int q = pc - RG_GT / 16;  dA = RC_GT + (q >> 2) * 80 + (2 * (q & 1)) * 16 + ((q >> 1) & 1) * 8; dB = dA + 16; return; }
+    if (pc < RG_NT / 16)  { const int q = pc - RG_MT / 16;  dA = RC_MT + (q >> 1) * 48 + (q & 1) * 16; dB = dA + 8; return; }
+    if (pc < RG_GAM / 16) { dA = RC_NT + (pc - RG_NT / 16) * 16; dB = dA + 8; return; }
+    dA = RC_GAM + (pc - RG_GAM / 16) * 16; dB = dA + 8;
 }
 #define CHAIN_LBAR do { asm volatile("" ::: "memory"); __builtin_amdgcn_s_waitcnt(0xC07F); __builtin_amdgcn_s_barrier(); asm volatile("" ::: "memory"); } while (0)
 __device__ __forceinline__ void chain_wg(LAS unsigned char* lds, int hb, const unsigned char* __restrict__ REC, float* __restrict__ Yb, int tid) {
@@ -517,9 +531,9 @@
     const size_t recstep = (size_t)8 * RG_BYTES;
     if (wave >= 4) {
         const int lt = tid - 256;
-        int pg[4], pd[4];
-#pragma unroll
-        for (int k = 0; k < 4; ++k) { int pc = lt + 256 * k; pc = pc < RC_PIECES ? pc : RC_PIECES - 1; pg[k] = pc * 16; pd[k] = chain_dst(pc); }
+        int pg[4], pdA[4], pdB[4];
+#pragma unroll
+        for (int k = 0; k < 4; ++k) { int pc = lt + 256 * k; pc = pc < RC_PIECES ? pc : RC_PIECES - 1; pg[k] = pc * 16; chain_dst(pc, pdA[k], pdB[k]); }
         v4u L[CH_RING][4];
 #pragma unroll
         for (int s = 0; s < CH_RING; ++s)
@@ -528,7 +542,7 @@
 #pragma unroll
         for (int s = 0; s < 2; ++s) {
 #pragma unroll
-            for (int k = 0; k < 4; ++k) *(LAS v4u*)(lds + s * RC_BYTES + pd[k]) = L[s][k];
+            for (int k = 0; k < 4; ++k) { *(LAS unsigned long long*)(lds + s * RC_BYTES + pdA[k]) = (unsigned long long)L[s][k].x | ((unsigned long long)L[s][k].y << 32); *(LAS unsigned long long*)(lds + s * RC_BYTES + pdB[k]) = (unsigned long long)L[s][k].z | ((unsigned long long)L[s][k].w << 32); }
 #pragma unroll
             for (int k = 0; k < 4; ++k) L[s][k] = *(const v4u*)(rec0 + (size_t)(CH_RING + s) * recstep + pg[k]);
         }
@@ -540,7 +554,7 @@
             for (int q = 0; q < CH_RING; ++q) {
                 const int cc = ck + q, s = (q + 2) % CH_RING, img = ((q + 2) % CH_NIMG) * RC_BYTES;
 #pragma unroll
-                for (int k = 0; k < 4; ++k) *(LAS v4u*)(lds + img + pd[k]) = L[s][k];
+                for (int k = 0; k < 4; ++k) { *(LAS unsigned long long*)(lds + img + pdA[k]) = (unsigned long long)L[s][k].x | ((unsigned long long)L[s][k].y << 32); *(LAS unsigned long long*)(lds + img + pdB[k]) = (unsigned long long)L[s][k].z | ((unsigned long long)L[s][k].w << 32); }
                 const int nx = (cc + 2 + CH_RING < NCK) ? cc + 2 + CH_RING : NCK - 1;
 #pragma unroll
                 for (int k = 0; k < 4; ++k) L[s][k] = *(const v4u*)(rec0 + (size_t)nx * recstep + pg[k]);
@@ -553,22 +567,23 @@
         for (int kt = 0; kt < 4; ++kt) ST[kt] = (f32x4){0.f, 0.f, 0.f, 0.f};
         const f32x4 z4 = (f32x4){0.f, 0.f, 0.f, 0.f};
         float* ybase = Yb + (size_t)b * SEQ * 512 + 64 * h + 16 * wave; const int yoff = 4 * g * 512 + c;
-        const int oA = RC_AT + c * 144 + g * 8, oR = RC_RT + c * 144 + g * 8, oBK = RC_BKT + c * 80 + g * 8, oG = RC_GT + c * 80 + g * 8;
+        const int oA = RC_AT + c * 144 + g * 16, oR = RC_RT + c * 144 + g * 16, oBK = RC_BKT + c * 80 + g * 16, oG = RC_GT + c * 80 + g * 16;
         const int oM = (g < 2) ? RC_MT + c * 48 + g * 16 : RC_AT + 128, oV16 = RC_VT + (16 * wave + c) * 48 + (g & 1) * 16, oV8 = RC_VT + (16 * wave + c) * 48 + g * 8, oT = RC_NT + c * 64 + g * 16, oGam = RC_GAM + g * 16;
         struct Ops { bf16x8_t aA0, aA1, aR0, aR1, am, bv, ag, abk[4]; f32x4 tt, gm[4]; unsigned long long vfr; };
-#define CHAIN_READ(O, in) do { \
-            O.aA0 = frag2((in) + oA, 32); O.aA1 = frag2((in) + oA + 64, 32); O.aR0 = frag2((in) + oR, 32); O.aR1 = frag2((in) + oR + 64, 32);     \
-            O.am = *(const LAS bf16x8_t*)((in) + oM); O.bv = *(const LAS bf16x8_t*)((in) + oV16);                                                 \
-            O.tt = *(const LAS f32x4*)((in) + oT);                                                                                                \
-            O.vfr = *(const LAS unsigned long long*)((in) + oV8);                                                                                 \
-            _Pragma("unroll") for (int kt = 0; kt < 4; ++kt) { O.abk[kt] = frag2((in) + oBK + kt * 16 * 80, 32); O.gm[kt] = *(const LAS f32x4*)((in) + oGam + kt * 64); }     \
-            O.ag = frag2((in) + oG, 32);                                                                                                          \
-        } while (0)
+#define CHAIN_READ_A(O, in) do {                                       \
+            O.aA0 = *(const LAS bf16x8_t*)((in) + oA); O.aA1 = *(const LAS bf16x8_t*)((in) + oA + 64); O.am = *(const LAS bf16x8_t*)((in) + oM); O.bv = *(const LAS bf16x8_t*)((in) + oV16); O.tt = *(const LAS f32x4*)((in) + oT); } while (0)
+#define CHAIN_READ_B(O, in) do {                                       \
+            O.aR0 = *(const LAS bf16x8_t*)((in) + oR); O.aR1 = *(const LAS bf16x8_t*)((in) + oR + 64); O.vfr = *(const LAS unsigned long long*)((in) + oV8); O.ag = *(const LAS bf16x8_t*)((in) + oG); } while (0)
+#define CHAIN_READ_C(O, in) do {                                       \
+            _Pragma("unroll") for (int kt = 0; kt < 4; ++kt) O.abk[kt] = *(const LAS bf16x8_t*)((in) + oBK + kt * 16 * 80); } while (0)
+#define CHAIN_READ_D(O, in) do {                                       \
+            _Pragma("unroll") for (int kt = 0; kt < 4; ++kt) O.gm[kt] = *(const LAS f32x4*)((in) + oGam + kt * 64); } while (0)
+#define CHAIN_READ(O, in) do { CHAIN_READ_A(O, in); CHAIN_READ_B(O, in); CHAIN_READ_C(O, in); CHAIN_READ_D(O, in); } while (0)
         CHAIN_LBAR;
         Ops opA, opB; CHAIN_READ(opA, lds);
         __builtin_amdgcn_s_waitcnt(0xC07F);
 #define CHAIN_STEP(cur, nxt, cc, IMGN) do { \
-            CHAIN_READ(nxt, lds + (IMGN) * RC_BYTES);                  \
+            CHAIN_READ_A(nxt, lds + (IMGN) * RC_BYTES);                \
             __builtin_amdgcn_sched_barrier(0); \
               \
             v4u s0, s1; \
@@ -578,23 +593,35 @@
               \
             const f32x4 xv = __builtin_amdgcn_mfma_f32_16x16x32_bf16(cur.am, cur.bv, z4, 0, 0, 0), xa = __builtin_amdgcn_mfma_f32_16x16x32_bf16(cur.aA0, bS0, z4, 0, 0, 0), xb = __builtin_amdgcn_mfma_f32_16x16x32_bf16(cur.aA1, bS1, z4, 0, 0, 0); \
             f32x4 xr = __builtin_amdgcn_mfma_f32_16x16x32_bf16(cur.aR0, bS0, z4, 0, 0, 0); \
+            __builtin_amdgcn_sched_barrier(0); \
+            CHAIN_READ_B(nxt, lds + (IMGN) * RC_BYTES); \
+            __builtin_amdgcn_sched_barrier(0); \
             xr = __builtin_amdgcn_mfma_f32_16x16x32_bf16(cur.aR1, bS1, xr, 0, 0, 0); \
             const f32x4 x = xa + xb + xv; \
               \
             f32x4 ua = __builtin_amdgcn_mfma_f32_16x16x4f32(cur.tt[0], x[0], z4, 0, 0, 0), ub = __builtin_amdgcn_mfma_f32_16x16x4f32(cur.tt[1], x[1], z4, 0, 0, 0); \
             ua = __builtin_amdgcn_mfma_f32_16x16x4f32(cur.tt[2], x[2], ua, 0, 0, 0); ub = __builtin_amdgcn_mfma_f32_16x16x4f32(cur.tt[3], x[3], ub, 0, 0, 0); \
+            __builtin_amdgcn_sched_barrier(0); \
+            CHAIN_READ_C(nxt, lds + (IMGN) * RC_BYTES); \
+            __builtin_amdgcn_sched_barrier(0); \
             const f32x4 u = ua + ub; \
             v4u uvw; uvw.x = cvtpk(u[0], u[1]); uvw.y = cvtpk(u[2], u[3]); uvw.z = (unsigned)cur.vfr; uvw.w = (unsigned)(cur.vfr >> 32);            \
             const bf16x8_t bUV = __builtin_bit_cast(bf16x8_t, uvw); \
               \
             _Pragma("unroll") for (int kt = 0; kt < 4; ++kt) ST[kt] = __builtin_amdgcn_mfma_f32_16x16x32_bf16(cur.abk[kt], bUV, ST[kt] * cur.gm[kt], 0, 0, 0); \
             const f32x4 y = __builtin_amdgcn_mfma_f32_16x16x32_bf16(cur.ag, bUV, xr, 0, 0, 0); \
+            __builtin_amdgcn_sched_barrier(0); \
+            CHAIN_READ_D(nxt, lds + (IMGN) * RC_BYTES); \
             { float* yc = ybase + (size_t)(16 * (cc)) * 512; _Pragma("unroll") for (int i = 0; i < 4; ++i) yc[yoff + i * 512] = y[i]; } \
             CHAIN_LBAR; \
         } while (0)
 #pragma unroll 1
         for (int cc = 0; cc < NCK; cc += 4) { CHAIN_STEP(opA, opB, cc, 1); CHAIN_STEP(opB, opA, cc + 1, 2); CHAIN_STEP(opA, opB, cc + 2, 3); CHAIN_STEP(opB, opA, cc + 3, 0); }
 #undef CHAIN_STEP
+#undef CHAIN_READ_A
+#undef CHAIN_READ_B
+#undef CHAIN_READ_C
+#undef CHAIN_READ_D
 #undef CHAIN_READ
     }
     __syncthreads();
@@ -634,11 +661,14 @@
         const bf16* row = PROJ + (size_t)(tok0 + ti) * IN_W;
         const v4u z4u = (v4u){0u, 0u, 0u, 0u};
         v4u Lb[4], Lc0[4], Lu0[4], Lc1[4], Lu1[4], Lc2[4], Lu2[4];
+        v4u yo[4]; f32x4 cwv[4][6];
 #pragma unroll
         for (int qq = 0; qq < 4; ++qq) { const int ch8 = ((tid & 15) + 16 * qq) * 8;
             Lb[qq] = *(const v4u*)(row + OFF_CB + ch8); Lc0[qq] = *(const v4u*)(row + OFF_CC + ch8); Lu0[qq] = *(const v4u*)(row + OFF_CU + ch8);
             Lc1[qq] = (t >= 1) ? *(const v4u*)(row - IN_W + OFF_CC + ch8) : z4u; Lu1[qq] = (t >= 1) ? *(const v4u*)(row - IN_W + OFF_CU + ch8) : z4u;
-            Lc2[qq] = (t >= 2) ? *(const v4u*)(row - 2 * IN_W + OFF_CC + ch8) : z4u; Lu2[qq] = (t >= 2) ? *(const v4u*)(row - 2 * IN_W + OFF_CU + ch8) : z4u; }
+            Lc2[qq] = (t >= 2) ? *(const v4u*)(row - 2 * IN_W + OFF_CC + ch8) : z4u; Lu2[qq] = (t >= 2) ? *(const v4u*)(row - 2 * IN_W + OFF_CU + ch8) : z4u;
+#pragma unroll
+            for (int kk = 0; kk < 3; ++kk) { cwv[qq][2 * kk] = *(const f32x4*)(cw + 512 * kk + ch8); cwv[qq][2 * kk + 1] = *(const f32x4*)(cw + 512 * kk + ch8 + 4); } }
 #pragma unroll
         for (int qq = 0; qq < 4; ++qq) {
             const int ch8 = ((tid & 15) + 16 * qq) * 8;
@@ -646,9 +676,11 @@
             unpack8(Lb[qq], cb); unpack8(Lc0[qq], c0); unpack8(Lu0[qq], u0); unpack8(Lc1[qq], c1); unpack8(Lu1[qq], u1); unpack8(Lc2[qq], c2); unpack8(Lu2[qq], u2);
             float y[8];
 #pragma unroll
-            for (int e = 0; e < 8; ++e) y[e] = cb[e] * (cw[ch8 + e] * (c2[e] * u2[e]) + cw[512 + ch8 + e] * (c1[e] * u1[e]) + cw[1024 + ch8 + e] * (c0[e] * u0[e]));
-            *(v4u*)(MIX + (size_t)(tok0 + ti) * D_MODEL + ch8) = __builtin_bit_cast(v4u, pack8(y));
-        }
+            for (int e = 0; e < 8; ++e) y[e] = cb[e] * (cwv[qq][e >> 2][e & 3] * (c2[e] * u2[e]) + cwv[qq][2 + (e >> 2)][e & 3] * (c1[e] * u1[e]) + cwv[qq][4 + (e >> 2)][e & 3] * (c0[e] * u0[e]));
+            yo[qq] = __builtin_bit_cast(v4u, pack8(y));
+        }
+#pragma unroll
+        for (int qq = 0; qq < 4; ++qq) *(v4u*)(MIX + (size_t)(tok0 + ti) * D_MODEL + ((tid & 15) + 16 * qq) * 8) = yo[qq];
     }
     {
         const int ti = tid >> 4, cq = tid & 15, t = (tok0 + ti) % SEQ;
@@ -755,15 +787,19 @@
         for (int mt = 0; mt < 2; ++mt)
 #pragma unroll
             for (int n2 = 0; n2 < 2; ++n2) au[mt][n2] = (f32x4){0.f, 0.f, 0.f, 0.f};
+        float v1c[2][2][8];
+#pragma unroll
+        for (int ks = 0; ks < 2; ++ks)
+#pragma unroll
+            for (int n2 = 0; n2 < 2; ++n2)
+#pragma unroll
+                for (int jx = 0; jx < 8; ++jx) v1c[ks][n2][jx] = W.v1[(size_t)(64 * h + 32 * ks + 8 * g + jx) * 32 + 16 * n2 + c];
 #pragma unroll
         for (int ks = 0; ks < 2; ++ks) {
             const bf16x8_t af0 = *(const LAS bf16x8_t*)(vt + (c * 72 + 32 * ks + 8 * g) * 2), af1 = *(const LAS bf16x8_t*)(vt + ((16 + c) * 72 + 32 * ks + 8 * g) * 2);
 #pragma unroll
             for (int n2 = 0; n2 < 2; ++n2) {
-                float col[8];
-#pragma unroll
-                for (int jx = 0; jx < 8; ++jx) col[jx] = W.v1[(size_t)(64 * h + 32 * ks + 8 * g + jx) * 32 + 16 * n2 + c];
-                const bf16x8_t bf = pack8(col);
+                const bf16x8_t bf = pack8(v1c[ks][n2]);
                 au[0][n2] = __builtin_amdgcn_mfma_f32_16x16x32_bf16(af0, bf, au[0][n2], 0, 0, 0); au[1][n2] = __builtin_amdgcn_mfma_f32_16x16x32_bf16(af1, bf, au[1][n2], 0, 0, 0);
             }
         }
@@ -840,6 +876,11 @@
         }
         asm volatile("" ::: "memory");
         shifted4(rwp, 16 * mt + 4 * g, first, mu_r, rr); shifted4(rwp + 512, 16 * mt + 4 * g, first, mu_k, kx); shifted4(rwp + 1024, 16 * mt + 4 * g, first, mu_v, vv);
+        unsigned long long vfw[4] = {0ull, 0ull, 0ull, 0ull};
+        if (layer > 0) {
+#pragma unroll
+            for (int i = 0; i < 4; ++i) vfw[i] = *(const unsigned long long*)((const bf16*)vfirst + (size_t)(tok0 + 16 * mt + 4 * g + i) * 512 + ch);
+        }
 #pragma unroll
         for (int i = 0; i < 4; ++i) {
             const size_t o = (size_t)(tok0 + 16 * mt + 4 * g + i) * 512 + ch;
@@ -852,7 +893,7 @@
                 kmq[e] = kx[i][e] * (1.f + (avm[i][e] - 1.f) * kav[e]);
                 bsum += rr[i][e] * kmq[e] * rkv[e];
             }
-            if (layer > 0) { float vf[4]; unpack4(*(const unsigned long long*)((const bf16*)vfirst + o), vf);
+            if (layer > 0) { float vf[4]; unpack4(vfw[i], vf);
 #pragma unroll
                 for (int e = 0; e < 4; ++e) vo[e] = vv[i][e] + (vf[e] - vv[i][e]) * fsigmoid(v0v[e] + agm[e][i]); }
             else { vo = (f32x4){vv[i][0], vv[i][1], vv[i][2], vv[i][3]}; *(unsigned long long*)((bf16*)vfirst + o) = (unsigned long long)cvtpk(vo[0], vo[1]) | ((unsigned long long)cvtpk(vo[2], vo[3]) << 32); }
@@ -995,6 +1036,9 @@
 }
 
 
+#define XB_EXIT 3520
+__device__ unsigned g_bar[4096];
+
 constexpr int NWAVES = 8;
 constexpr size_t MiB = 1u << 20;
 constexpr size_t WS_CTL = 0;
@@ -1012,7 +1056,7 @@
 constexpr size_t WS_SSP = 1 * MiB;
 constexpr size_t WS_END = 504 * MiB;
 constexpr int N_SCAN_WG = BATCH * 8;
-constexpr int LDS_BYTES = 147456;
+constexpr int LDS_BYTES = 163840;
 
 struct Params { const float* in[28]; float* out; unsigned char* ws; int ph_lo, ph_hi; };
 
@@ -1057,7 +1101,7 @@
 }
 constexpr int CJ_TOTAL = (D_MODEL / 64) * (D_MODEL / 32) + (D_MODEL / 64) * (D_FF / 32) + (D_FF / 64) * (D_MODEL / 32);
 #ifndef CJ_EARLY
-#define CJ_EARLY 6144
+#define CJ_EARLY 8192
 #endif
 constexpr int GIN_FULL = (M_TOK / 256) * (IN_W / 256) - 2 * 256;
 
@@ -1069,7 +1113,7 @@
 #endif
 #ifndef REP_ATT
 #define REP_ATT 1
-#define STAGGER_UP 6
+#define STAGGER_UP 0
 #endif
 #ifndef DUP0
 #define DUP0 0
@@ -1087,7 +1131,7 @@
     volatile LAS unsigned* bst = (volatile LAS unsigned*)(lds + LDS_BYTES - 64);
     if (threadIdx.x < 16) bst[threadIdx.x] = 0u;
     __syncthreads();
-    XcdBarrier xbar = xcd_barrier_post((unsigned*)(ws + WS_CTL), bst);
+    XcdBarrier xbar = xcd_barrier_post(g_bar, bst);
     for (int ph = p.ph_lo; ph < p.ph_hi; ++ph) {
         if (ph > p.ph_lo) xcd_barrier(xbar);
         int tid = threadIdx.x; asm volatile("" : "+v"(tid));
@@ -1116,6 +1160,19 @@
             for (int st_ = 0; st_ < ((bx >> 3) & 3) * STAGGER_UP; ++st_) __builtin_amdgcn_s_sleep(8);
             pg8::Gemm g{HN, (const bf16*)(wt + WT_IN), M_TOK, IN_W, D_MODEL}; pg8::StaticOrder S; S.init(M_TOK, IN_W, G, bx);
             pg8::EpiBf16<0> E{PROJ, IN_W, SSP};
+            {
+                pg8::Unit u0;
+                if (S.next(0, u0)) {
+                    LAS float* rsl = (LAS float*)(lds + pg8::STAGE_BYTES);
+                    const int r = tid >> 1, hh = tid & 1; const f32x4* sp = (const f32x4*)(SSP + (size_t)(u0.pm * 256 + r) * 32 + 16 * hh);
+                    const f32x4 a = sp[0], b = sp[1], c4 = sp[2], d = sp[3];
+                    float t = (((a[0] + a[1]) + (a[2] + a[3])) + ((b[0] + b[1]) + (b[2] + b[3]))) + (((c4[0] + c4[1]) + (c4[2] + c4[3])) + ((d[0] + d[1]) + (d[2] + d[3])));
+                    t += __shfl_xor(t, 1);
+                    if (hh == 0) rsl[r] = __builtin_amdgcn_rsqf(t * (1.f / 2048.f) + 1e-6f);
+                    __syncthreads();
+                    E.rs_lds = rsl; E.rs_pm = u0.pm;
+                }
+            }
             pg8::gemm_phase<pg8::EpiBf16<0>, pg8::StaticOrder, true, true>(lds, g, S, E);
             if (G == 256 && bx >= GIN_FULL) conv_job(p, ws, l, 0, CJ_EARLY, (bx - GIN_FULL) * NWAVES + wave, (G - GIN_FULL) * NWAVES, (LAS float*)(lds + wave * 16384), lane);
         } else if (sub == 4) {
@@ -1148,7 +1205,7 @@
             if (bx < N_SCAN_WG) for (int rep_ = 0; rep_ < REP_SCAN; ++rep_) chain_wg(lds, bx, (const unsigned char*)scanb, scanb + 8 * SB, tid);
             else for (int pass = 0; pass < 2; ++pass) {
                 if ((((bx - N_SCAN_WG) ^ pass) & 1) == 0) {
-                    for (int rep_ = 0; rep_ < REP_ATT; ++rep_) attn_wg(lds, bx - N_SCAN_WG, G - N_SCAN_WG, (G - N_SCAN_WG) % 8 == 0, PROJ, p.in[4] + l * 64, p.in[5] + l * 64, p.in[6] + l * 8, p.in[7] + l * 64, p.in[8] + l * 64, p.in[27], MIX, (bf16*)((unsigned char*)p.out + OUT_DILO), (float*)((unsigned char*)p.out + OUT_DILL), tid);
+                    for (int rep_ = 0; rep_ < REP_ATT; ++rep_) attn_wg(lds, bx - N_SCAN_WG, G - N_SCAN_WG, (G - N_SCAN_WG) % 8 == 0, PROJ, p.in[4] + l * 64, p.in[5] + l * 64, p.in[6] + l * 8, p.in[7] + l * 64, p.in[8] + l * 64, p.in[27], MIX, (bf16*)((unsigned char*)p.out + OUT_DILO), (float*)((unsigned char*)p.out + OUT_DILL), (float*)((unsigned char*)p.out + OUT_SC2), tid);
                     __syncthreads();
                 } else {
                     conv_job(p, ws, l, (G == 256) ? CJ_EARLY : 0, CJ_TOTAL + ((l + 1 < DEPTH) ? (D_MODEL / 64) * (IN_W / 32) : 0), (bx - N_SCAN_WG) * NWAVES + wave, (G - N_SCAN_WG) * NWAVES, (LAS float*)(lds + wave * 16384), lane);
@@ -1159,6 +1216,12 @@
             float* scanb = (float*)(ws + WS_SCAN); const size_t SB = (size_t)M_TOK * 512;
             for (int m = gw; m < M_TOK; m += NGW) post_token((size_t)m, lane, scanb + 8 * SB, (const bf16*)(scanb + 6 * SB), (const bf16*)(scanb + 5 * SB), (const float*)((unsigned char*)p.out + OUT_SC2), p.in[18] + l * 512, p.in[19] + l * 512, (const bf16*)((unsigned char*)p.out + OUT_DILO), (const float*)((unsigned char*)p.out + OUT_DILL), MIX);
         }
+    }
+    if (p.ph_hi - p.ph_lo > 1) {
+        __syncthreads();
+        if (threadIdx.x == 0) bst[4] = (xb_add(&g_bar[XB_EXIT], 1u) == gridDim.x - 1u) ? 1u : 0u;
+        __syncthreads();
+        if (bst[4] != 0u) { for (int i = threadIdx.x; i < 4096; i += NWAVES * 64) __hip_atomic_store(&g_bar[i], 0u, __ATOMIC_RELAXED, __HIP_MEMORY_SCOPE_AGENT); }
     }
 }
 
@@ -1183,6 +1246,5 @@
     Params P{};
     for (int i = 0; i < 28; ++i) P.in[i] = (const float*)d_in[i];
     P.out = (float*)d_out; P.ws = (unsigned char*)d_ws;
-    hipMemsetAsync((char*)d_ws + WS_CTL, 0, 65536, stream);
     launch_range(P, 0, N_PHASES, grid, stream);
 }
```

Result: faster. 1.613 ms, median of 2 (-4.7%).
